# Kernel optimization log

Hardware: AMD Instinct MI355X
Metric: run time of the kernel (lower is better)

## Reference

```python
"""Hybrid bidirectional encoder block (Hymba-style parallel head groups).

One layer:  h = RMSNorm(x);  [q|k|v|u] = h @ W_in  (one combined input projection)
  head group A (half the mixing width, 8 heads x 64): 2-D neighbourhood attention over the
      token grid (row = t // 64, col = t % 64), window min(8, ROWS) x 16 clamped inside the grid,
      per-head QK RMS-norm, learned per-head relative-position bias over the 2-D offset.
  head group B (other half, 4 channel groups x 128): multi-scale centred mean pooling
      (windows 2/4/8/16, cumulative-sum form, border windows average valid positions only)
      minus the token, per-group linear map, learned per-channel scale.
  x = x + concat(A, B) @ W_out;   x = x + SwiGLU(RMSNorm(x)).
Inputs: x (BATCH, SEQ, D_MODEL) float32 plus per-layer parameters stacked on a leading DEPTH axis.
Output: (BATCH, SEQ, D_MODEL).
"""
import jax, jax.numpy as jnp
from jax import lax

D_MODEL = 1024
BATCH = 16
SEQ = 4096
DEPTH = 1

GRID_W = 64
NA_WIDTH = D_MODEL // 2
NA_HEADS = 8
NA_HEAD_DIM = NA_WIDTH // NA_HEADS
WIN_ROWS_MAX = 8
WIN_COLS = 16
POOL_WIDTH = D_MODEL - NA_WIDTH
POOL_WINDOWS = (2, 4, 8, 16)
POOL_GROUPS = len(POOL_WINDOWS)
POOL_GROUP_DIM = POOL_WIDTH // POOL_GROUPS
MIX_WIDTH = NA_WIDTH + POOL_WIDTH
IN_WIDTH = 3 * NA_WIDTH + POOL_WIDTH
D_FF = -(-8 * D_MODEL // (3 * 256)) * 256
EPS = 1e-6


def rms_norm(x, g):
    xf = x.astype(jnp.float32)
    y = xf * lax.rsqrt(jnp.mean(xf * xf, axis=-1, keepdims=True) + EPS)
    return (y * g.astype(jnp.float32)).astype(x.dtype)


def neighbourhood_attention(q, k, v, rpb):
    B, T, H, Dh = q.shape
    rows = T // GRID_W
    wr = min(WIN_ROWS_MAX, rows)
    q = q.reshape(B, rows, GRID_W, H, Dh)
    k = k.reshape(B, rows, GRID_W, H, Dh)
    v = v.reshape(B, rows, GRID_W, H, Dh)
    row_start = jnp.clip(jnp.arange(rows) - wr // 2, 0, rows - wr)
    cols = jnp.arange(GRID_W)
    col_idx = jnp.clip(cols - WIN_COLS // 2, 0, GRID_W - WIN_COLS)[:, None] + jnp.arange(WIN_COLS)
    col_rel = col_idx - cols[:, None] + (WIN_COLS - 1)
    rpb_cols = rpb.astype(jnp.float32)[:, :, col_rel]
    scale = Dh ** -0.5

    def one_row(r):
        rs = row_start[r]
        kb = lax.dynamic_slice_in_dim(k, rs, wr, axis=1)
        vb = lax.dynamic_slice_in_dim(v, rs, wr, axis=1)
        kg = kb[:, :, col_idx]
        vg = vb[:, :, col_idx]
        qr = lax.dynamic_index_in_dim(q, r, axis=1, keepdims=False)
        row_rel = rs + jnp.arange(wr) - r + (WIN_ROWS_MAX - 1)
        bias = jnp.transpose(rpb_cols[:, row_rel], (0, 2, 1, 3))
        s = jnp.einsum('bqhd,bwqkhd->bhqwk', qr, kg,
                       preferred_element_type=jnp.float32) * scale + bias[None]
        p = jax.nn.softmax(s.reshape(B, H, GRID_W, wr * WIN_COLS), axis=-1)
        p = p.reshape(B, H, GRID_W, wr, WIN_COLS).astype(v.dtype)
        return jnp.einsum('bhqwk,bwqkhd->bqhd', p, vg)

    out = lax.map(one_row, jnp.arange(rows))
    return jnp.moveaxis(out, 0, 1).reshape(B, T, H * Dh)


def multiscale_pool(u, w_pool, pool_scale):
    B, T, C = u.shape
    uf = u.astype(jnp.float32)
    csum = jnp.concatenate([jnp.zeros((B, 1, C), jnp.float32), jnp.cumsum(uf, axis=1)], axis=1)
    t = jnp.arange(T)
    outs = []
    for g, w in enumerate(POOL_WINDOWS):
        sl = slice(g * POOL_GROUP_DIM, (g + 1) * POOL_GROUP_DIM)
        lo = jnp.clip(t - w // 2, 0, T)
        hi = jnp.clip(t + w // 2, 0, T)
        cg = csum[:, :, sl]
        mean = (cg[:, hi] - cg[:, lo]) / (hi - lo).astype(jnp.float32)[:, None]
        outs.append(mean - uf[:, :, sl])
    d = jnp.stack(outs, axis=2).astype(u.dtype)
    y = jnp.einsum('btgc,gcd->btgd', d, w_pool).reshape(B, T, C)
    return y * pool_scale


def setup_inputs(seed: int = 0) -> dict:
    key = jax.random.key(seed)
    ks = jax.random.split(key, 14)
    f32 = jnp.float32
    nrm = lambda k, shape, fan_in: jax.random.normal(k, shape, f32) * fan_in ** -0.5
    gain = lambda k, shape: 1.0 + 0.02 * jax.random.normal(k, shape, f32)
    return {
        "x": jax.random.normal(ks[0], (BATCH, SEQ, D_MODEL), f32),
        "norm1_g": gain(ks[1], (DEPTH, D_MODEL)),
        "w_in": nrm(ks[2], (DEPTH, D_MODEL, IN_WIDTH), D_MODEL),
        "q_norm_g": gain(ks[3], (DEPTH, NA_HEAD_DIM)),
        "k_norm_g": gain(ks[4], (DEPTH, NA_HEAD_DIM)),
        "rpb": 0.1 * jax.random.normal(ks[5], (DEPTH, NA_HEADS, 2 * WIN_ROWS_MAX - 1, 2 * WIN_COLS - 1), f32),
        "w_pool": nrm(ks[6], (DEPTH, POOL_GROUPS, POOL_GROUP_DIM, POOL_GROUP_DIM), POOL_GROUP_DIM),
        "pool_scale": gain(ks[7], (DEPTH, POOL_WIDTH)),
        "w_out": nrm(ks[8], (DEPTH, MIX_WIDTH, D_MODEL), MIX_WIDTH),
        "norm2_g": gain(ks[9], (DEPTH, D_MODEL)),
        "w_gate": nrm(ks[10], (DEPTH, D_MODEL, D_FF), D_MODEL),
        "w_up": nrm(ks[11], (DEPTH, D_MODEL, D_FF), D_MODEL),
        "w_down": nrm(ks[12], (DEPTH, D_FF, D_MODEL), D_FF),
    }


def reference(x, norm1_g, w_in, q_norm_g, k_norm_g, rpb, w_pool, pool_scale, w_out,
              norm2_g, w_gate, w_up, w_down):
    B, T, _ = x.shape
    for l in range(DEPTH):
        h = rms_norm(x, norm1_g[l])
        proj = h @ w_in[l]
        q = proj[..., :NA_WIDTH].reshape(B, T, NA_HEADS, NA_HEAD_DIM)
        k = proj[..., NA_WIDTH:2 * NA_WIDTH].reshape(B, T, NA_HEADS, NA_HEAD_DIM)
        v = proj[..., 2 * NA_WIDTH:3 * NA_WIDTH].reshape(B, T, NA_HEADS, NA_HEAD_DIM)
        u = proj[..., 3 * NA_WIDTH:]
        q = rms_norm(q, q_norm_g[l])
        k = rms_norm(k, k_norm_g[l])
        a = neighbourhood_attention(q, k, v, rpb[l])
        p = multiscale_pool(u, w_pool[l], pool_scale[l])
        x = x + jnp.concatenate([a, p], axis=-1) @ w_out[l]
        h2 = rms_norm(x, norm2_g[l])
        x = x + (jax.nn.silu(h2 @ w_gate[l]) * (h2 @ w_up[l])) @ w_down[l]
    return x
```

## Files before the change

kernel.hip:

```cpp
#include <hip/hip_runtime.h>
#include <cstdio>
#include <cstdint>

#define LAS __attribute__((address_space(3)))
#define GAS __attribute__((address_space(1)))
typedef unsigned short bf16_t;
typedef short bf16x8 __attribute__((ext_vector_type(8)));
typedef short s16x4 __attribute__((ext_vector_type(4)));
typedef float f32x4 __attribute__((ext_vector_type(4)));
typedef float f32x2 __attribute__((ext_vector_type(2)));
typedef unsigned u32x4 __attribute__((ext_vector_type(4)));
typedef unsigned u32x2 __attribute__((ext_vector_type(2)));

constexpr int BATCH = 16, SEQ = 4096, D = 1024, M = BATCH * SEQ;
constexpr int NA = 512, NHEAD = 8, HD = 64, NIN = 2048, FF = 2816, NGU = 2 * FF;
constexpr float EPS = 1e-6f;
constexpr float LOG2E = 1.4426950408889634f;

__host__ __device__ __forceinline__ size_t tl_off(int row, int k, int K) { return ((((size_t)(row >> 4) * (size_t)(K >> 5)) + (size_t)(k >> 5)) << 9) + (size_t)((row & 15) * 32 + (k & 31)); }

__device__ __forceinline__ unsigned cvt_pk_bf16(float lo, float hi) { unsigned r; asm volatile("v_cvt_pk_bf16_f32 %0, %1, %2" : "=v"(r) : "v"(lo), "v"(hi)); return r; }

namespace pg8 {
constexpr int BM = 256, BK = 64, HALF = 128, HTB = HALF * BK * 2, STAGE_BYTES = 8 * HTB, NXCD = 8, WGM = 8;

__host__ __device__ __forceinline__ int lds_byte(int r, int c) { const int st = (r >> 4) * 2 + (c >> 5), rr = r & 15, cc = c & 31, ob = rr * 64 + cc * 2; return st * 1024 + (ob ^ (((ob >> 9) & 1) << 5)); }
__host__ __device__ __forceinline__ void stage_rc(int b, int& R, int& C) { const int st = b / 1024, sb = b % 1024, swz = sb ^ (((sb >> 9) & 1) << 5); R = (st >> 1) * 16 + swz / 64; C = (st & 1) * 32 + (swz % 64) / 2; }
__host__ __device__ __forceinline__ int perm32(int rho) { const int n = rho >> 4, i = rho & 15; return 8 * (i >> 2) + 4 * n + (i & 3); }

struct Unit { int pm, pn; };
struct Gemm { const bf16_t* A; const bf16_t* Bt; int M, N, K; };

struct StaticOrder {
    int nM, nN, nwg, G, c;
    __host__ __device__ void init(int M_, int N_, int G_, int c_) { nM = M_ / BM; nN = N_ / BM; nwg = nM * nN; G = G_; c = c_; }
    __host__ __device__ bool next(int i, Unit& u) const {
        const long L = (long)i * G + c; if (L >= nwg) return false;
        int wgid = (int)L; { const int q = nwg / NXCD, r = nwg % NXCD, xcd = wgid % NXCD, off = wgid / NXCD; wgid = (xcd < r ? xcd * (q + 1) : r * (q + 1) + (xcd - r) * q) + off; }
        const int nig = WGM * nN, gid = wgid / nig, fm = gid * WGM, gsz = (nM - fm) < WGM ? (nM - fm) : WGM;
        u.pm = fm + ((wgid % nig) % gsz); u.pn = (wgid % nig) / gsz; return true;
    }
    __device__ __forceinline__ void a_ready(const Unit&) const {}
    __device__ __forceinline__ void done(const Unit&) const {}
};

struct RevOrder : StaticOrder {
    __host__ __device__ bool next(int i, Unit& u) const { const bool ok = StaticOrder::next(i, u); if (ok) u.pm = nM - 1 - u.pm; return ok; }
};


struct EpiIn {
    static constexpr bool PERM = true, AFTER_DRAIN = false;
    bf16_t* QKVZ; const LAS float* gl;
    __device__ __forceinline__ void operator()(const f32x4 (&acc)[2][2][4][2], const Unit& u, int wr, int wc, int fr, int fq) const {
        const int kind = u.pn >> 1;
        const int row0 = u.pm * BM + wr * 64 + fr;
        const int head = 4 * (u.pn & 1) + wc; const size_t rstride = kind < 3 ? HD : NA;
        bf16_t* base = QKVZ + (size_t)kind * ((size_t)M * NA) + 8 * fq
                     + (kind < 3 ? ((size_t)((row0 >> 12) * NHEAD + head) * SEQ + (row0 & (SEQ - 1))) * HD : (size_t)row0 * NA + head * HD);
        if (kind < 2) {
            const LAS float* g = gl + 64 * kind + 8 * fq;
            f32x4 gv[2][2];
#pragma unroll
            for (int bj = 0; bj < 2; ++bj)
#pragma unroll
                for (int n = 0; n < 2; ++n) gv[bj][n] = *(const LAS f32x4*)(g + 32 * bj + 4 * n);
            float ss[8];
#pragma unroll
            for (int i = 0; i < 8; ++i) { const int ai = i >> 2, m = i & 3; float a = 0.f;
#pragma unroll
                for (int bj = 0; bj < 2; ++bj)
#pragma unroll
                    for (int n = 0; n < 2; ++n) { const f32x4 v = acc[ai][bj][m][n]; a += (v[0] * v[0] + v[1] * v[1]) + (v[2] * v[2] + v[3] * v[3]); }
                ss[i] = a; }
#pragma unroll
            for (int i = 0; i < 8; ++i) ss[i] += __shfl_xor(ss[i], 16);
#pragma unroll
            for (int i = 0; i < 8; ++i) ss[i] += __shfl_xor(ss[i], 32);
#pragma unroll
            for (int i = 0; i < 8; ++i) { const int ai = i >> 2, m = i & 3;
                bf16_t* rowp = base + (size_t)(ai * HALF + m * 16) * rstride;
                const float r = __builtin_amdgcn_rsqf(ss[i] * (1.0f / 64.0f) + EPS);
#pragma unroll
                for (int bj = 0; bj < 2; ++bj) {
                    const f32x4 v0 = acc[ai][bj][m][0] * r * gv[bj][0], v1 = acc[ai][bj][m][1] * r * gv[bj][1];
                    u32x4 w; w.x = cvt_pk_bf16(v0[0], v0[1]); w.y = cvt_pk_bf16(v0[2], v0[3]); w.z = cvt_pk_bf16(v1[0], v1[1]); w.w = cvt_pk_bf16(v1[2], v1[3]);
                    *(u32x4*)(rowp + bj * 32) = w; }
            }
        } else {
#pragma unroll
            for (int ai = 0; ai < 2; ++ai)
#pragma unroll
                for (int m = 0; m < 4; ++m) {
                    bf16_t* rowp = base + (size_t)(ai * HALF + m * 16) * rstride;
#pragma unroll
                    for (int bj = 0; bj < 2; ++bj) {
                        const f32x4 v0 = acc[ai][bj][m][0], v1 = acc[ai][bj][m][1];
                        u32x4 w; w.x = cvt_pk_bf16(v0[0], v0[1]); w.y = cvt_pk_bf16(v0[2], v0[3]); w.z = cvt_pk_bf16(v1[0], v1[1]); w.w = cvt_pk_bf16(v1[2], v1[3]);
                        *(u32x4*)(rowp + bj * 32) = w; }
                }
        }
    }
};

struct EpiOut {
    static constexpr bool PERM = true, AFTER_DRAIN = false;
    const bf16_t* XN; const float* rrow; const float* g1; bf16_t* XB; float* ss;
    __device__ __forceinline__ void operator()(const f32x4 (&acc)[2][2][4][2], const Unit& u, int wr, int wc, int fr, int fq) const {
        const int row0 = u.pm * BM + wr * 64 + fr, col0 = u.pn * BM + wc * 32 + 8 * fq;
        const size_t off0 = (size_t)row0 * D + col0;
        const bf16_t* __restrict__ xp = XN + tl_off(row0, col0, D); bf16_t* __restrict__ bp = XB + tl_off(row0, col0, D);
        f32x4 gi[2][2];
#pragma unroll
        for (int bj = 0; bj < 2; ++bj)
#pragma unroll
            for (int n = 0; n < 2; ++n) { const f32x4 gv = *(const f32x4*)(g1 + col0 + bj * HALF + 4 * n);
                gi[bj][n] = (f32x4){__builtin_amdgcn_rcpf(gv[0]), __builtin_amdgcn_rcpf(gv[1]), __builtin_amdgcn_rcpf(gv[2]), __builtin_amdgcn_rcpf(gv[3])}; }
        u32x4 xa[8][2]; float rr[8], part[8];
#pragma unroll
        for (int i = 0; i < 8; ++i) rr[i] = rrow[row0 + (i >> 2) * HALF + (i & 3) * 16];
#define EO_LOAD(i) do { const size_t o_ = (size_t)((((i) >> 2) * 8 + ((i) & 3)) * (D / 32)) * 512; xa[i][0] = *(const u32x4*)(xp + o_); xa[i][1] = *(const u32x4*)(xp + o_ + 4 * 512); } while (0)
        EO_LOAD(0); EO_LOAD(1); EO_LOAD(2); EO_LOAD(3);
        asm volatile("" ::: "memory");
#pragma unroll
        for (int i = 0; i < 8; ++i) { const int ai = i >> 2, m = i & 3; const size_t o_ = (size_t)(ai * HALF + m * 16) * D; float p = 0.f;
#pragma unroll
            for (int bj = 0; bj < 2; ++bj) { const u32x4 w_ = xa[i][bj];
                const f32x4 x0 = {__builtin_bit_cast(float, w_.x << 16), __builtin_bit_cast(float, w_.x & 0xffff0000u), __builtin_bit_cast(float, w_.y << 16), __builtin_bit_cast(float, w_.y & 0xffff0000u)};
                const f32x4 x1 = {__builtin_bit_cast(float, w_.z << 16), __builtin_bit_cast(float, w_.z & 0xffff0000u), __builtin_bit_cast(float, w_.w << 16), __builtin_bit_cast(float, w_.w & 0xffff0000u)};
                const f32x4 v0 = acc[ai][bj][m][0] + x0 * (gi[bj][0] * rr[i]), v1 = acc[ai][bj][m][1] + x1 * (gi[bj][1] * rr[i]);
                u32x4 w; w.x = cvt_pk_bf16(v0[0], v0[1]); w.y = cvt_pk_bf16(v0[2], v0[3]); w.z = cvt_pk_bf16(v1[0], v1[1]); w.w = cvt_pk_bf16(v1[2], v1[3]);
                *(u32x4*)(bp + (size_t)((ai * 8 + m) * (D / 32) + 4 * bj) * 512) = w;
                p += (v0[0] * v0[0] + v0[1] * v0[1]) + (v0[2] * v0[2] + v0[3] * v0[3]) + (v1[0] * v1[0] + v1[1] * v1[1]) + (v1[2] * v1[2] + v1[3] * v1[3]); }
            part[i] = p;
            if (i + 4 < 8) { EO_LOAD((i + 4) & 7); }
            asm volatile("" ::: "memory"); }
#undef EO_LOAD
#pragma unroll
        for (int i = 0; i < 8; ++i) part[i] += __shfl_xor(part[i], 16);
#pragma unroll
        for (int i = 0; i < 8; ++i) part[i] += __shfl_xor(part[i], 32);
        if (fq == 0) {
#pragma unroll
            for (int i = 0; i < 8; ++i) atomicAdd(ss + row0 + (i >> 2) * HALF + (i & 3) * 16, part[i]);
        }
    }
};

struct EpiGU {
    static constexpr bool PERM = true, AFTER_DRAIN = false;
    bf16_t* ACT; const float* ss;
    __device__ __forceinline__ void operator()(const f32x4 (&acc)[2][2][4][2], const Unit& u, int wr, int wc, int fr, int fq) const {
        const int row0 = u.pm * BM + wr * 64 + fr, col0 = u.pn * HALF + wc * 32 + 8 * fq;
        float sv[8];
#pragma unroll
        for (int i = 0; i < 8; ++i) sv[i] = ss[row0 + (i >> 2) * HALF + (i & 3) * 16];
        asm volatile("" ::: "memory");
#pragma unroll
        for (int i = 0; i < 8; ++i) { const int ai = i >> 2, m = i & 3;
            const float rstd = __builtin_amdgcn_rsqf(sv[i] * (1.0f / (float)D) + EPS), ne = -LOG2E * rstd, r2 = rstd * rstd;
            unsigned w[4];
#pragma unroll
            for (int n = 0; n < 2; ++n)
#pragma unroll
                for (int h = 0; h < 2; ++h) {
                    const f32x2 g = {acc[ai][0][m][n][2 * h], acc[ai][0][m][n][2 * h + 1]}, up = {acc[ai][1][m][n][2 * h], acc[ai][1][m][n][2 * h + 1]};
                    const f32x2 t = g * ne; f32x2 e; e.x = __builtin_amdgcn_exp2f(t.x); e.y = __builtin_amdgcn_exp2f(t.y);
                    const f32x2 d = e + 1.0f; f32x2 r; r.x = __builtin_amdgcn_rcpf(d.x); r.y = __builtin_amdgcn_rcpf(d.y);
                    const f32x2 a = (g * up) * (r * r2);
                    w[2 * n + h] = cvt_pk_bf16(a.x, a.y); }
            *(u32x4*)(ACT + tl_off(row0 + ai * HALF + m * 16, col0, FF)) = (u32x4){w[0], w[1], w[2], w[3]};
        }
    }
};

struct EpiDown {
    static constexpr bool PERM = true, AFTER_DRAIN = false;
    const bf16_t* XB; float* out;
    __device__ __forceinline__ void operator()(const f32x4 (&acc)[2][2][4][2], const Unit& u, int wr, int wc, int fr, int fq) const {
        const int row0 = u.pm * BM + wr * 64 + fr, col0 = u.pn * BM + wc * 32 + 8 * fq;
        const size_t off0 = (size_t)row0 * D + col0;
        const bf16_t* __restrict__ bp = XB + tl_off(row0, col0, D); float* __restrict__ op = out + off0;
        u32x4 xa[8][2];
#define ED_LOAD(i) do { const size_t o_ = (size_t)((((i) >> 2) * 8 + ((i) & 3)) * (D / 32)) * 512; xa[i][0] = *(const u32x4*)(bp + o_); xa[i][1] = *(const u32x4*)(bp + o_ + 4 * 512); } while (0)
        ED_LOAD(0); ED_LOAD(1); ED_LOAD(2); ED_LOAD(3);
        asm volatile("" ::: "memory");
#pragma unroll
        for (int i = 0; i < 8; ++i) { const int ai = i >> 2, m = i & 3; const size_t o_ = (size_t)(ai * HALF + m * 16) * D;
#pragma unroll
            for (int bj = 0; bj < 2; ++bj) { const u32x4 w = xa[i][bj];
                const f32x4 r0 = {__builtin_bit_cast(float, w.x << 16), __builtin_bit_cast(float, w.x & 0xffff0000u), __builtin_bit_cast(float, w.y << 16), __builtin_bit_cast(float, w.y & 0xffff0000u)};
                const f32x4 r1 = {__builtin_bit_cast(float, w.z << 16), __builtin_bit_cast(float, w.z & 0xffff0000u), __builtin_bit_cast(float, w.w << 16), __builtin_bit_cast(float, w.w & 0xffff0000u)};
                *(f32x4*)(op + o_ + bj * HALF) = acc[ai][bj][m][0] + r0; *(f32x4*)(op + o_ + bj * HALF + 4) = acc[ai][bj][m][1] + r1; }
            if (i + 4 < 8) { ED_LOAD((i + 4) & 7); }
            asm volatile("" ::: "memory"); }
#undef ED_LOAD
    }
};

template <class Epi, class Sched, bool ALIGN_EPI = false, bool SP2 = false, bool A_TILED = true>
__device__ __forceinline__ void gemm_phase(LAS unsigned char* lds, const Gemm g, const Sched& S, const Epi& E) {
    const int tid = threadIdx.x, wid = __builtin_amdgcn_readfirstlane(tid >> 6), lane = tid & 63, wr = wid >> 2, wc = wid & 3, fr = lane & 15, fq = lane >> 4;
    const int K = g.K, nt = K / BK;
    unsigned voffA[2], voffB[2];
#pragma unroll
    for (int i = 0; i < 2; ++i) { int R, C; stage_rc(tid * 16 + i * 8192, R, C); const int Rb = Epi::PERM ? ((R & ~31) + perm32(R & 31)) : R;
        voffA[i] = A_TILED ? (unsigned)tl_off(R, C, K) * 2u : (unsigned)(R * K + C) * 2u; voffB[i] = (unsigned)tl_off(Rb, C, K) * 2u; }
    const size_t kstepA = A_TILED ? (size_t)2048 : (size_t)(BK * 2), kstepB = 2048;
    const size_t hstep = (size_t)HALF * K * 2;
    const size_t tstep = 2 * hstep;
    const unsigned ldsw = (unsigned)wid * 1024u;
    const int aoff = lds_byte(wr * 64 + fr, fq * 8), boff = lds_byte(wc * 32 + fr, fq * 8);
#define PG8_SA(b, h) (((b) * 2 + (h)) * HTB)
#define PG8_SB(b, h) ((4 + (b) * 2 + (h)) * HTB)
#define PG8_STAGE(bufoff, gbase, voff) do { _Pragma("unroll") for (int _i = 0; _i < 2; ++_i) \
        __builtin_amdgcn_global_load_lds((const unsigned*)((const char*)(gbase) + (voff)[_i]), (LAS unsigned*)(lds + (bufoff) + ldsw + _i * 8192), 16, 0, 0); } while (0)
#define PG8_LDA(dst, b, h) do { _Pragma("unroll") for (int m = 0; m < 4; ++m) _Pragma("unroll") for (int k = 0; k < 2; ++k) dst[m][k] = *(const LAS bf16x8*)(lds + PG8_SA(b, h) + aoff + m * 2048 + k * 1024); } while (0)
#define PG8_LDB(dst, b, h) do { _Pragma("unroll") for (int n = 0; n < 2; ++n) _Pragma("unroll") for (int k = 0; k < 2; ++k) dst[n][k] = *(const LAS bf16x8*)(lds + PG8_SB(b, h) + boff + n * 2048 + k * 1024); } while (0)
#define PG8_MMA(ai, bj, At, Bt) do { __builtin_amdgcn_s_setprio(1); _Pragma("unroll") for (int m = 0; m < 4; ++m) _Pragma("unroll") for (int n = 0; n < 2; ++n) _Pragma("unroll") for (int k = 0; k < 2; ++k) \
        acc[ai][bj][m][n] = __builtin_amdgcn_mfma_f32_16x16x32_bf16(Bt[n][k], At[m][k], acc[ai][bj][m][n], 0, 0, 0); __builtin_amdgcn_s_setprio(0); } while (0)
#define PG8_WAIT_V(n) asm volatile("s_waitcnt vmcnt(" #n ")" ::: "memory")
#define PG8_WAIT_L(n) asm volatile("s_waitcnt lgkmcnt(" #n ")" ::: "memory")
#define PG8_BAR __builtin_amdgcn_s_barrier()
#define PG8_SCHED __builtin_amdgcn_sched_barrier(0)
    Unit cur, nxt; int ui = 0;
    if (!S.next(0, cur)) return;
    f32x4 acc[2][2][4][2];
#pragma unroll
    for (int a = 0; a < 2; ++a)
#pragma unroll
        for (int b = 0; b < 2; ++b)
#pragma unroll
            for (int m = 0; m < 4; ++m)
#pragma unroll
                for (int n = 0; n < 2; ++n) acc[a][b][m][n] = (f32x4){0.f, 0.f, 0.f, 0.f};
    bf16x8 At[4][2], B0[2][2], B1[2][2];
    const char* cA = (const char*)g.A + (size_t)cur.pm * tstep; const char* cB = (const char*)g.Bt + (size_t)cur.pn * tstep;
    S.a_ready(cur);
    if constexpr (SP2) {
        PG8_STAGE(PG8_SB(0, 0), cB, voffB); PG8_STAGE(PG8_SB(0, 1), cB + hstep, voffB); PG8_STAGE(PG8_SA(0, 0), cA, voffA); PG8_STAGE(PG8_SA(0, 1), cA + hstep, voffA);
        if (wr == 1) PG8_BAR;
        PG8_WAIT_V(2); PG8_BAR;
        PG8_STAGE(PG8_SB(1, 0), cB + kstepB, voffB); PG8_STAGE(PG8_SA(1, 0), cA + kstepA, voffA); PG8_STAGE(PG8_SB(1, 1), cB + hstep + kstepB, voffB);
        PG8_WAIT_V(6); PG8_BAR;
    } else {
        PG8_STAGE(PG8_SB(0, 0), cB, voffB); PG8_STAGE(PG8_SA(0, 0), cA, voffA); PG8_STAGE(PG8_SB(0, 1), cB + hstep, voffB); PG8_STAGE(PG8_SA(0, 1), cA + hstep, voffA);
        if (wr == 1) PG8_BAR;
        PG8_WAIT_V(4); PG8_BAR;
        PG8_STAGE(PG8_SB(1, 0), cB + kstepB, voffB); PG8_STAGE(PG8_SA(1, 0), cA + kstepA, voffA); PG8_STAGE(PG8_SB(1, 1), cB + hstep + kstepB, voffB);
        PG8_WAIT_V(6); PG8_BAR;
    }
    for (;;) {
        const bool has_next = S.next(ui + 1, nxt);
        const char* nA = has_next ? (const char*)g.A + (size_t)nxt.pm * tstep : cA; const char* nB = has_next ? (const char*)g.Bt + (size_t)nxt.pn * tstep : cB;
        for (int t = 0; t < nt; t += 2) {
            const bool last = (t == nt - 2);
            const char* a1 = cA + (size_t)(t + 1) * kstepA;
            const char* a2 = last ? nA : cA + (size_t)(t + 2) * kstepA; const char* b2 = last ? nB : cB + (size_t)(t + 2) * kstepB;
            const char* a3 = a2 + kstepA; const char* b3 = b2 + kstepB;
            if (last && has_next) S.a_ready(nxt);
            if constexpr (SP2) {
            PG8_LDB(B0, 0, 0); PG8_LDB(B1, 0, 1); PG8_SCHED; PG8_LDA(At, 0, 0); PG8_STAGE(PG8_SA(1, 1), a1 + hstep, voffA);
            PG8_WAIT_V(8); PG8_WAIT_L(0); PG8_BAR; PG8_MMA(0, 0, At, B0); PG8_MMA(0, 1, At, B1); PG8_BAR; PG8_SCHED;
            PG8_LDA(At, 0, 1); PG8_STAGE(PG8_SB(0, 0), b2, voffB); PG8_STAGE(PG8_SB(0, 1), b2 + hstep, voffB); PG8_STAGE(PG8_SA(0, 0), a2, voffA);
            PG8_WAIT_V(8); PG8_WAIT_L(0); PG8_BAR; PG8_MMA(1, 0, At, B0); PG8_MMA(1, 1, At, B1); PG8_BAR; PG8_SCHED;
            PG8_LDB(B0, 1, 0); PG8_LDB(B1, 1, 1); PG8_SCHED; PG8_LDA(At, 1, 0); PG8_STAGE(PG8_SA(0, 1), a2 + hstep, voffA);
            PG8_WAIT_V(8); PG8_WAIT_L(0); PG8_BAR; PG8_MMA(0, 0, At, B0); PG8_MMA(0, 1, At, B1); PG8_BAR; PG8_SCHED;
            PG8_LDA(At, 1, 1); PG8_STAGE(PG8_SB(1, 0), b3, voffB); PG8_STAGE(PG8_SB(1, 1), b3 + hstep, voffB); PG8_STAGE(PG8_SA(1, 0), a3, voffA);
            PG8_WAIT_V(8); PG8_WAIT_L(0); PG8_BAR; PG8_MMA(1, 0, At, B0); PG8_MMA(1, 1, At, B1); PG8_BAR; PG8_SCHED;
            } else {
            PG8_LDB(B0, 0, 0); PG8_SCHED; PG8_LDA(At, 0, 0); PG8_STAGE(PG8_SA(1, 1), a1 + hstep, voffA);
            PG8_WAIT_L(8); PG8_BAR; PG8_WAIT_L(0); PG8_MMA(0, 0, At, B0); PG8_BAR; PG8_SCHED;
            PG8_LDB(B1, 0, 1); PG8_STAGE(PG8_SB(0, 0), b2, voffB);
            PG8_BAR; PG8_WAIT_L(0); PG8_MMA(0, 1, At, B1); PG8_BAR;
            PG8_LDA(At, 0, 1); PG8_STAGE(PG8_SA(0, 0), a2, voffA);
            PG8_BAR; PG8_WAIT_L(0); PG8_MMA(1, 0, At, B0); PG8_BAR; PG8_SCHED;
            PG8_STAGE(PG8_SB(0, 1), b2 + hstep, voffB);
            PG8_WAIT_V(6); PG8_BAR; PG8_MMA(1, 1, At, B1); PG8_BAR;
            PG8_LDB(B0, 1, 0); PG8_SCHED; PG8_LDA(At, 1, 0); PG8_STAGE(PG8_SA(0, 1), a2 + hstep, voffA);
            PG8_WAIT_L(8); PG8_BAR; PG8_WAIT_L(0); PG8_MMA(0, 0, At, B0); PG8_BAR; PG8_SCHED;
            PG8_LDB(B1, 1, 1); PG8_STAGE(PG8_SB(1, 0), b3, voffB);
            PG8_BAR; PG8_WAIT_L(0); PG8_MMA(0, 1, At, B1); PG8_BAR;
            PG8_LDA(At, 1, 1); PG8_STAGE(PG8_SA(1, 0), a3, voffA);
            PG8_BAR; PG8_WAIT_L(0); PG8_MMA(1, 0, At, B0); PG8_BAR; PG8_SCHED;
            PG8_STAGE(PG8_SB(1, 1), b3 + hstep, voffB);
            PG8_WAIT_V(6); PG8_BAR; PG8_MMA(1, 1, At, B1); PG8_BAR;
            }
        }
        if constexpr (ALIGN_EPI) { if (wr == 0) PG8_BAR; }
        if constexpr (!Epi::AFTER_DRAIN) { E(acc, cur, wr, wc, fr, fq); S.done(cur); }
        if (!has_next) break;
#pragma unroll
        for (int a = 0; a < 2; ++a)
#pragma unroll
            for (int b = 0; b < 2; ++b)
#pragma unroll
                for (int m = 0; m < 4; ++m)
#pragma unroll
                    for (int n = 0; n < 2; ++n) acc[a][b][m][n] = (f32x4){0.f, 0.f, 0.f, 0.f};
        cur = nxt; cA = nA; cB = nB; ++ui;
        if constexpr (ALIGN_EPI) { if (wr == 1) PG8_BAR; }
    }
    PG8_WAIT_V(0);
    if constexpr (!ALIGN_EPI) { if (wr == 0) PG8_BAR; }
    PG8_BAR;
#undef PG8_SA
#undef PG8_SB
#undef PG8_STAGE
#undef PG8_LDA
#undef PG8_LDB
#undef PG8_MMA
#undef PG8_WAIT_V
#undef PG8_WAIT_L
#undef PG8_BAR
#undef PG8_SCHED
}
}

constexpr int NWAVES = 8;
#ifndef MK_N_LAUNCHES
#define MK_N_LAUNCHES 1
#endif
constexpr int N_LAUNCHES = MK_N_LAUNCHES;
constexpr int PER_PHASE = 6;
#ifndef PG8_SP2
#define PG8_SP2 true
#endif

constexpr size_t MiB = 1u << 20;
constexpr size_t WS_CTL = 0, CTL_ZERO_BYTES = 1 * MiB;
constexpr size_t WS_WIN = 2 * MiB;
constexpr size_t WS_WOUT = 6 * MiB;
constexpr size_t WS_WGU = 8 * MiB;
constexpr size_t WS_WDN = 20 * MiB;
constexpr size_t WS_XN = 32 * MiB;
constexpr size_t WS_QKVZ = 160 * MiB;
constexpr size_t WS_ACT = 416 * MiB;
constexpr size_t WS_XB = 768 * MiB;
constexpr size_t WS_END = 896 * MiB;
static_assert(WS_WGU + (size_t)NGU * D * 2 <= WS_WDN && WS_WDN + (size_t)D * FF * 2 <= WS_XN && WS_ACT + (size_t)M * FF * 2 <= WS_END, "d_ws map");
constexpr int CW_BAR = 4096;
constexpr int CW_SS = 65536;
static_assert((size_t)(CW_SS + 2 * M) * 4 <= CTL_ZERO_BYTES, "ss, rrow inside the control region");

constexpr int RING_OFF = 0, RING_BYTES = 131072;
constexpr int LDSCTL_OFF = 157696, MISC_OFF = LDSCTL_OFF + 320;
constexpr int LDS_GAIN_OFF = LDSCTL_OFF + 512;
constexpr int LDS_BYTES = 163840;

typedef GAS unsigned gu32;
#define RLX_AGENT __ATOMIC_RELAXED, __HIP_MEMORY_SCOPE_AGENT
#define LDS_WAIT() asm volatile("s_waitcnt lgkmcnt(0)" ::: "memory")
__device__ __forceinline__ unsigned f2bf(float f) { unsigned u = __builtin_bit_cast(unsigned, f); return (u + 0x7fffu + ((u >> 16) & 1u)) >> 16; }
__device__ __forceinline__ unsigned pk2(float lo, float hi) { return f2bf(lo) | (f2bf(hi) << 16); }
__device__ __forceinline__ float bflo(unsigned w) { return __builtin_bit_cast(float, w << 16); }
__device__ __forceinline__ float bfhi(unsigned w) { return __builtin_bit_cast(float, w & 0xffff0000u); }

#define XB_TMO      128
#define XB_XCNT(j)  (256  + 64 * (j))
#define XB_XSUB(j)  (1280 + 64 * (j))
#define XB_XGEN(j)  (2304 + 64 * (j))
#define XB_TOP      3328
#define XB_TOPGEN   3392
#define XCD_BAR_WORDS 3456
#define XB_SPIN_CAP (1u << 18)

__device__ __forceinline__ unsigned xb_ld(unsigned* p)              { return __hip_atomic_load(p, __ATOMIC_RELAXED, __HIP_MEMORY_SCOPE_AGENT); }
__device__ __forceinline__ unsigned xb_add(unsigned* p, unsigned v) { return __hip_atomic_fetch_add(p, v, __ATOMIC_RELAXED, __HIP_MEMORY_SCOPE_AGENT); }
__device__ __forceinline__ unsigned xb_xcc_id() { return (unsigned)__builtin_amdgcn_s_getreg((3 << 11) | 20) & 0xFu; }
#define XB_SPIN(cond, bar) do { unsigned _sp = 0; while (cond) { __builtin_amdgcn_s_sleep(1); \
    if ((++_sp & 255u) == 0u) { if (xb_ld(&(bar)[XB_TMO])) break; if (_sp > XB_SPIN_CAP) { atomicAdd(&(bar)[XB_TMO], 1u); break; } } } } while (0)

struct XcdBarrier { unsigned* bar; unsigned x; volatile LAS unsigned* st; };

__device__ __forceinline__ XcdBarrier xcd_barrier_post(unsigned* bar, volatile LAS unsigned* st) {
    XcdBarrier b; b.bar = bar; b.x = xb_xcc_id(); b.st = st;
    if (threadIdx.x == 0) (void)xb_add(&bar[XB_XCNT(b.x)], 1u);
    return b;
}
__device__ __forceinline__ void xcd_barrier_complete(unsigned* bar, unsigned x, unsigned& nloc, unsigned& nx) {
    const unsigned G = gridDim.x * gridDim.y * gridDim.z;
    unsigned sum, cnt, mine, sp = 0u;
    for (;;) {
        sum = 0u; cnt = 0u; mine = 0u;
#pragma unroll
        for (unsigned j = 0; j < 16; ++j) { const unsigned c = xb_ld(&bar[XB_XCNT(j)]); sum += c; cnt += (c > 0u) ? 1u : 0u; mine = (j == x) ? c : mine; }
        if (sum == G) break;
        __builtin_amdgcn_s_sleep(1);
        if ((++sp & 255u) == 0u) { if (xb_ld(&bar[XB_TMO])) break; if (sp > XB_SPIN_CAP) { atomicAdd(&bar[XB_TMO], 1u); break; } }
    }
    nloc = mine > 0u ? mine : 1u; nx = cnt > 0u ? cnt : 1u;
}
__device__ __forceinline__ void xcd_barrier(const XcdBarrier& b) {
    asm volatile("s_waitcnt vmcnt(0)" ::: "memory");
    __syncthreads();
    if (threadIdx.x == 0) {
        unsigned* bar = b.bar;
        __builtin_amdgcn_s_waitcnt(0);
        unsigned nloc = b.st[0], nx = b.st[1];
        if (nloc == 0u) { xcd_barrier_complete(bar, b.x, nloc, nx); b.st[0] = nloc; b.st[1] = nx; }
        const unsigned old = xb_add(&bar[XB_XSUB(b.x)], 1u);
        const unsigned gen = old / nloc;
        if (old + 1u == (gen + 1u) * nloc) {
            __builtin_amdgcn_fence(__ATOMIC_RELEASE, "agent");
            asm volatile("s_waitcnt vmcnt(0)" ::: "memory");
            const unsigned og = xb_add(&bar[XB_TOP], 1u);
            const unsigned tg = og / nx;
            if (og + 1u == (tg + 1u) * nx) xb_add(&bar[XB_TOPGEN], 1u);
            else XB_SPIN(xb_ld(&bar[XB_TOPGEN]) == tg, bar);
            __builtin_amdgcn_fence(__ATOMIC_ACQUIRE, "agent");
            xb_add(&bar[XB_XGEN(b.x)], 1u);
            asm volatile("s_waitcnt vmcnt(0)" ::: "memory");
        } else {
            XB_SPIN(xb_ld(&bar[XB_XGEN(b.x)]) == gen, bar);
            __builtin_amdgcn_fence(__ATOMIC_ACQUIRE, "agent");
            asm volatile("s_waitcnt vmcnt(0)" ::: "memory");
        }
    }
    __syncthreads();
}

struct Frame {
    LAS unsigned char* lds;
    volatile LAS unsigned* MISC;
    gu32* ctl;
    int tid, lane, wave;
    int vcu, G;
    const float *x, *g1, *w_in, *gq, *gk, *rpb, *w_pool, *pscale, *w_out, *g2, *w_gate, *w_up, *w_down;
    float* out;
    bf16_t *Win_t, *Wout_t, *Wgu_t, *Wdn_t;
    bf16_t *XN, *QKVZ, *XB, *ACT;
    float* ss; float* rrow; bf16_t* MIX;
};

__device__ __forceinline__ float wave_sum(float v) {
#pragma unroll
    for (int o = 1; o < 64; o <<= 1) v += __shfl_xor(v, o);
    return v;
}

__device__ __forceinline__ void p0_tile_out(bf16_t* WT, int K, int drow0, int k0, LAS float* scr, int lane) {
    LDS_WAIT(); asm volatile("" ::: "memory");
    const int c = lane & 7;
#pragma unroll
    for (int j = 0; j < 4; ++j) { const int n = (lane >> 3) + 8 * j; const LAS float* s = scr + (8 * c) * 33 + n;
        u32x4 o; o.x = pk2(s[0 * 33], s[1 * 33]); o.y = pk2(s[2 * 33], s[3 * 33]); o.z = pk2(s[4 * 33], s[5 * 33]); o.w = pk2(s[6 * 33], s[7 * 33]);
        *(GAS u32x4*)(WT + tl_off(drow0 + n, k0 + 8 * c, K)) = o; }
    LDS_WAIT(); asm volatile("" ::: "memory");
}
__device__ __forceinline__ void p0_transpose_item(const float* W, int ldw, int K, int k0, int n0, const float* gkv, bf16_t* WT, int drow0, LAS float* scr, int lane) {
#pragma unroll
    for (int i = 0; i < 32; ++i) { const int kk = 2 * i + (lane >> 5); float v = W[(size_t)(k0 + kk) * ldw + n0 + (lane & 31)]; if (gkv) v *= gkv[k0 + kk]; scr[kk * 33 + (lane & 31)] = v; }
    p0_tile_out(WT, K, drow0, k0, scr, lane);
}
__device__ __forceinline__ void p0_fold_item(const float* w_in, const float* w_pool, const float* pscale, int k0, int n0z, bf16_t* WT, int drow0, int lane) {
    const int n = lane & 31, kh = lane >> 5, g = n0z >> 7, d = (n0z & 127) + n;
    float acc[4] = {0.f, 0.f, 0.f, 0.f};
    const float* wrow = w_in + (size_t)(k0 + 4 * kh) * NIN + 3 * NA + 128 * g;
    const float* wp = w_pool + (size_t)g * 128 * 128 + d;
#pragma unroll 8
    for (int c4 = 0; c4 < 32; ++c4) {
        const float p0 = wp[(4 * c4 + 0) * 128], p1 = wp[(4 * c4 + 1) * 128], p2 = wp[(4 * c4 + 2) * 128], p3 = wp[(4 * c4 + 3) * 128];
#pragma unroll
        for (int i = 0; i < 4; ++i) { const f32x4 w = *(const f32x4*)(wrow + (size_t)i * NIN + 4 * c4); acc[i] += (w[0] * p0 + w[1] * p1) + (w[2] * p2 + w[3] * p3); }
    }
    const float ps = pscale[n0z + n];
    float hi[4];
#pragma unroll
    for (int i = 0; i < 4; ++i) { acc[i] *= ps; hi[i] = __shfl(acc[i], (lane + 32) & 63); }
    if (lane < 32) { u32x4 o; o.x = pk2(acc[0], acc[1]); o.y = pk2(acc[2], acc[3]); o.z = pk2(hi[0], hi[1]); o.w = pk2(hi[2], hi[3]);
        *(GAS u32x4*)(WT + tl_off(drow0 + n, k0, D)) = o; }
}
__device__ __forceinline__ int win_drow(int n0) { const int pn = n0 >> 8, c = n0 & 255; return 256 * pn + 128 * ((c >> 5) & 1) + 32 * (c >> 6); }

template <int R> __device__ __forceinline__ void rms_rows(const float* x, const f32x4 (&gg)[4], bf16_t* XN, float* rrow, int m0, int lane) {
    f32x4 v[R][4]; float s[R];
#pragma unroll
    for (int r = 0; r < R; ++r) { const GAS f32x4* xr = (const GAS f32x4*)(x + (size_t)(m0 + r) * D) + lane;
#pragma unroll
        for (int j = 0; j < 4; ++j) v[r][j] = xr[64 * j]; }
#pragma unroll
    for (int r = 0; r < R; ++r) { float a = 0.f;
#pragma unroll
        for (int j = 0; j < 4; ++j) a += (v[r][j].x * v[r][j].x + v[r][j].y * v[r][j].y) + (v[r][j].z * v[r][j].z + v[r][j].w * v[r][j].w);
        s[r] = a; }
#pragma unroll
    for (int o = 1; o < 64; o <<= 1) {
#pragma unroll
        for (int r = 0; r < R; ++r) s[r] += __shfl_xor(s[r], o); }
#pragma unroll
    for (int r = 0; r < R; ++r) { const float ms = s[r] * (1.f / D) + EPS, rstd = __builtin_amdgcn_rsqf(ms);
        if (lane == 0) rrow[m0 + r] = ms * rstd;
        bf16_t* orow = XN + tl_off(m0 + r, 4 * lane, D);
#pragma unroll
        for (int j = 0; j < 4; ++j) *(GAS unsigned long long*)(orow + (size_t)j * 8 * 512) = (unsigned long long)pk2(v[r][j].x * rstd * gg[j].x, v[r][j].y * rstd * gg[j].y) | ((unsigned long long)pk2(v[r][j].z * rstd * gg[j].z, v[r][j].w * rstd * gg[j].w) << 32); }
}

struct P0Item { const float* W; const float* gk; bf16_t* WT; int ldw, K, k0, n0, drow0; };
__device__ __forceinline__ void p0_prologue(Frame& F) {
    LAS float* scr = (LAS float*)(F.lds + RING_OFF + F.wave * 16384);
    const int gw = F.vcu * NWAVES + F.wave, NGW = F.G * NWAVES, lane = F.lane;
    constexpr int KB = D / 64;
    constexpr int I_QKV = KB * (3 * NA / 32), I_O = KB * (D / 32), I_G = KB * (FF / 32), I_DN = (FF / 64) * (D / 32);
    constexpr int NITEMS = I_QKV + I_O + 2 * I_G + I_DN;
    for (int it = gw; it < (D / 8) * (NA / 32); it += NGW) { const int nb = it & 15, kb = it >> 4; p0_fold_item(F.w_in, F.w_pool, F.pscale, 8 * kb, 32 * nb, F.Win_t, win_drow(3 * NA + 32 * nb), lane); }
    f32x4 gg[4];
#pragma unroll
    for (int j = 0; j < 4; ++j) gg[j] = *((const f32x4*)F.g1 + lane + 64 * j);
    const int RPW = (M + F.G - 1) / F.G, rbeg = F.vcu * RPW, rend = (rbeg + RPW) < M ? (rbeg + RPW) : M, nb8 = (rend - rbeg) / 8;
    volatile LAS unsigned* tick = F.MISC + 16;
    int it = gw; bool rows_left = true;
    while (it < NITEMS || rows_left) {
        const bool has_item = it < NITEMS; P0Item I{};
        if (has_item) {
            int r = it;
            if (r < I_QKV) { const int nb = r % (3 * NA / 32), kb = r / (3 * NA / 32); I = P0Item{F.w_in, nullptr, F.Win_t, NIN, D, 64 * kb, 32 * nb, win_drow(32 * nb)}; }
            else if ((r -= I_QKV) < I_O) { const int nb = r % (D / 32), kb = r / (D / 32); I = P0Item{F.w_out, nullptr, F.Wout_t, D, D, 64 * kb, 32 * nb, 32 * nb}; }
            else if ((r -= I_O) < 2 * I_G) { const int up = r >= I_G; if (up) r -= I_G; const int nb = r % (FF / 32), kb = r / (FF / 32), n0 = 32 * nb;
                I = P0Item{up ? F.w_up : F.w_gate, F.g2, F.Wgu_t, FF, D, 64 * kb, n0, 256 * (n0 >> 7) + (n0 & 127) + 128 * up}; }
            else { r -= 2 * I_G; const int nb = r % (D / 32), kb = r / (D / 32); I = P0Item{F.w_down, nullptr, F.Wdn_t, D, FF, 64 * kb, 32 * nb, 32 * nb}; }
        }
        float wv[32];
        if (has_item) {
#pragma unroll
            for (int i = 0; i < 32; ++i) { const int kk = 2 * i + (lane >> 5); wv[i] = I.W[(size_t)(I.k0 + kk) * I.ldw + I.n0 + (lane & 31)]; }
        }
        int m0 = 0;
        if (rows_left) { unsigned t = 0; if (lane == 0) t = __hip_atomic_fetch_add((LAS unsigned*)tick, 1u, __ATOMIC_RELAXED, __HIP_MEMORY_SCOPE_WORKGROUP);
            t = __builtin_amdgcn_readfirstlane(t); rows_left = (int)t < nb8; m0 = rbeg + 8 * (int)t; }
        f32x4 v[8][4];
        if (rows_left) {
#pragma unroll
            for (int r = 0; r < 8; ++r) { const GAS f32x4* xr = (const GAS f32x4*)(F.x + (size_t)(m0 + r) * D) + lane;
#pragma unroll
                for (int j = 0; j < 4; ++j) v[r][j] = xr[64 * j]; }
        }
        if (has_item) {
            if (I.gk) {
#pragma unroll
                for (int i = 0; i < 32; ++i) wv[i] *= I.gk[I.k0 + 2 * i + (lane >> 5)];
            }
#pragma unroll
            for (int i = 0; i < 32; ++i) scr[(2 * i + (lane >> 5)) * 33 + (lane & 31)] = wv[i];
            p0_tile_out(I.WT, I.K, I.drow0, I.k0, scr, lane);
        }
        if (rows_left) {
            float s[8];
#pragma unroll
            for (int r = 0; r < 8; ++r) { float a = 0.f;
#pragma unroll
                for (int j = 0; j < 4; ++j) a += (v[r][j].x * v[r][j].x + v[r][j].y * v[r][j].y) + (v[r][j].z * v[r][j].z + v[r][j].w * v[r][j].w);
                s[r] = a; }
#pragma unroll
            for (int o = 1; o < 64; o <<= 1) {
#pragma unroll
                for (int r = 0; r < 8; ++r) s[r] += __shfl_xor(s[r], o); }
#pragma unroll
            for (int r = 0; r < 8; ++r) { const float ms = s[r] * (1.f / D) + EPS, rstd = __builtin_amdgcn_rsqf(ms);
                if (lane == 0) F.rrow[m0 + r] = ms * rstd;
                bf16_t* orow = F.XN + tl_off(m0 + r, 4 * lane, D);
#pragma unroll
                for (int j = 0; j < 4; ++j) *(GAS unsigned long long*)(orow + (size_t)j * 8 * 512) = (unsigned long long)pk2(v[r][j].x * rstd * gg[j].x, v[r][j].y * rstd * gg[j].y) | ((unsigned long long)pk2(v[r][j].z * rstd * gg[j].z, v[r][j].w * rstd * gg[j].w) << 32); }
        }
        it += NGW;
    }
    if (F.wave == 0) for (int m = rbeg + 8 * nb8; m < rend; ++m) rms_rows<1>(F.x, gg, F.XN, F.rrow, m, lane);
}

constexpr int AT_IMG = 15 * 40 * 128;
constexpr int AT_A = 0;
constexpr int AT_B = AT_IMG;
constexpr int AT_TAB = 2 * AT_IMG;
static_assert(AT_TAB + 15 * 64 * 4 <= LDSCTL_OFF, "attention LDS map");
__device__ __forceinline__ int rs_of(int r) { int v = r - 4; v = v < 0 ? 0 : v; return v > 56 ? 56 : v; }

struct AttnUnit { int b, h, jh, r0, krow_lo, nrows; };
__device__ __forceinline__ AttnUnit attn_decode(int un) {
    AttnUnit u; const int bh = un >> 4, rc = (un >> 1) & 7; u.jh = un & 1; u.b = bh >> 3; u.h = bh & 7;
    u.r0 = 8 * rc; u.krow_lo = rs_of(u.r0); u.nrows = rs_of(u.r0 + 7) + 8 - u.krow_lo;
    return u;
}
__device__ __forceinline__ void glds16(const void* gsrc, unsigned lds_dst) { unsigned keep;
    asm volatile("s_mov_b32 %0, m0\n\ts_mov_b32 m0, %2\n\ts_nop 0\n\tglobal_load_lds_dwordx4 %1, off\n\ts_mov_b32 m0, %0" : "=&s"(keep) : "v"(gsrc), "s"(lds_dst) : "memory"); }
#define ATT_WAIT_BAR() do { asm volatile("s_waitcnt vmcnt(0) lgkmcnt(0)" ::: "memory"); __builtin_amdgcn_s_barrier(); asm volatile("" ::: "memory"); } while (0)
template <int KIND> __device__ __forceinline__ void attn_dma(unsigned dst, const bf16_t* src, const AttnUnit& u, int wid, int lane) {
    const int np = u.nrows * 5;
    const char* base = (const char*)(src + ((size_t)(u.b * NHEAD + u.h) * SEQ + u.krow_lo * 64 + 24 * u.jh) * HD);
#pragma unroll
    for (int it = 0; it < 10; ++it) {
        const int pi = it * 8 + wid;
        if (pi < np) {
            const int w = (pi * 205) >> 10, p = pi - 5 * w, c = 8 * p + (lane >> 3);
            const int sw = (KIND == 0) ? (((c >> 1) & 1) | (((c >> 3) & 3) << 1)) : ((((c >> 1) & 1) << 1) | (((c >> 3) & 1) << 2));
            const int ch = (lane & 7) ^ sw;
            const char* gp = base + (w * 64 + c) * (HD * 2) + ch * 16;
            glds16(gp, (unsigned)__builtin_amdgcn_readfirstlane(dst + pi * 1024));
        }
    }
}

__device__ __forceinline__ void p2_attention(Frame& F, const bf16_t* Qg, const bf16_t* Kg, const bf16_t* Vg, bf16_t* MIX) {
    const int lane = F.lane, wid = F.wave;
    LAS unsigned char* lds = F.lds;
    const unsigned lds0 = (unsigned)(size_t)F.lds;
    const int q = lane & 15, g = lane >> 4;
    constexpr int NUNITS = BATCH * NHEAD * 16, UW = 8;
    for (int uidx = F.vcu * UW; uidx < NUNITS; uidx += F.G * UW) {
        const int h = (uidx >> 4) & 7;
        __syncthreads();
        {   LAS float* tab = (LAS float*)(lds + AT_TAB);
            for (int i = F.tid; i < 15 * 64; i += NWAVES * 64) { const int rr = i >> 6, cc = (i & 63) - 16; tab[i] = (cc >= 0 && cc < 31) ? F.rpb[h * 465 + rr * 31 + cc] * LOG2E : 0.f; } }
        AttnUnit u = attn_decode(uidx);
        attn_dma<0>(lds0 + AT_A, Kg, u, wid, lane);
        bf16x8 qf[2][2];
#pragma unroll
        for (int jb = 0; jb < 2; ++jb) { const bf16_t* qp = Qg + ((size_t)(u.b * NHEAD + u.h) * SEQ + (u.r0 + wid) * 64 + 32 * u.jh + 16 * jb + q) * HD + 8 * g; qf[jb][0] = *(const bf16x8*)qp; qf[jb][1] = *(const bf16x8*)(qp + 32); }
        ATT_WAIT_BAR();
        for (int ui = 0; ui < UW; ++ui) {
            asm volatile("" : "+v"(qf[0][0]), "+v"(qf[0][1]), "+v"(qf[1][0]), "+v"(qf[1][1]));
            attn_dma<1>(lds0 + AT_B, Vg, u, wid, lane);
            const int r = u.r0 + wid, rs = rs_of(r), wbase = rs - u.krow_lo;
            u32x4 pw[2][8]; float il[2];
#pragma unroll
            for (int jb = 0; jb < 2; ++jb) {
                const int o = 8 * jb, kcol0 = 24 * u.jh + o, cq = 32 * u.jh + 16 * jb + q;
                int cs = cq - 8; cs = cs < 0 ? 0 : cs; cs = cs > 48 ? 48 : cs;
                f32x4 sc[8][2];
                {
                    const int fk = ((q >> 1) & 1) | (((jb + (q >> 2)) & 3) << 1), x0 = g ^ fk;
                    const LAS unsigned char* ka = lds + AT_A + (wbase * 40 + o + 8 * (q >> 2) + (q & 3)) * 128;
                    const LAS unsigned char* k0p = ka + x0 * 16;
                    const LAS unsigned char* k1p = ka + (x0 ^ 4) * 16;
#pragma unroll
                    for (int wl = 0; wl < 8; ++wl)
#pragma unroll
                        for (int blk = 0; blk < 2; ++blk) {
                            const bf16x8 k0 = *(const LAS bf16x8*)(k0p + wl * 5120 + blk * 512), k1 = *(const LAS bf16x8*)(k1p + wl * 5120 + blk * 512);
                            f32x4 a = (f32x4){0.f, 0.f, 0.f, 0.f};
                            a = __builtin_amdgcn_mfma_f32_16x16x32_bf16(k0, qf[jb][0], a, 0, 0, 0);
                            a = __builtin_amdgcn_mfma_f32_16x16x32_bf16(k1, qf[jb][1], a, 0, 0, 0);
                            sc[wl][blk] = a;
                        }
                }
                const LAS float* tab = (const LAS float*)(lds + AT_TAB) + (rs - r + 7) * 64 + 16 + (kcol0 - cq + 15) + 8 * g;
                const int voff = kcol0 + 8 * g - cs;
                float mx = -INFINITY;
#pragma unroll
                for (int wl = 0; wl < 8; ++wl)
#pragma unroll
                    for (int blk = 0; blk < 2; ++blk)
#pragma unroll
                        for (int e = 0; e < 4; ++e) {
                            const int ep = 4 * blk + e;
                            float s_ = sc[wl][blk][e] + tab[wl * 64 + ep];
                            s_ = ((unsigned)(voff + ep) < 16u) ? s_ : -INFINITY;
                            sc[wl][blk][e] = s_; mx = fmaxf(mx, s_);
                        }
                mx = fmaxf(mx, __shfl_xor(mx, 16)); mx = fmaxf(mx, __shfl_xor(mx, 32));
                float l = 0.f;
#pragma unroll
                for (int wl = 0; wl < 8; ++wl) {
                    float p[8];
#pragma unroll
                    for (int blk = 0; blk < 2; ++blk)
#pragma unroll
                        for (int e = 0; e < 4; ++e) { p[4 * blk + e] = __builtin_amdgcn_exp2f(sc[wl][blk][e] - mx); l += p[4 * blk + e]; }
                    pw[jb][wl].x = cvt_pk_bf16(p[0], p[1]); pw[jb][wl].y = cvt_pk_bf16(p[2], p[3]); pw[jb][wl].z = cvt_pk_bf16(p[4], p[5]); pw[jb][wl].w = cvt_pk_bf16(p[6], p[7]);
                }
                l += __shfl_xor(l, 16); l += __shfl_xor(l, 32);
                il[jb] = __builtin_amdgcn_rcpf(l);
            }
            ATT_WAIT_BAR();
            AttnUnit un = u; bf16x8 nq[2][2];
#pragma unroll
            for (int jb = 0; jb < 2; ++jb) { nq[jb][0] = qf[jb][0]; nq[jb][1] = qf[jb][1]; }
            if (ui < UW - 1) {
                un = attn_decode(uidx + ui + 1);
                attn_dma<0>(lds0 + AT_A, Kg, un, wid, lane);
#pragma unroll
                for (int jb = 0; jb < 2; ++jb) { const bf16_t* qp = Qg + ((size_t)(un.b * NHEAD + un.h) * SEQ + (un.r0 + wid) * 64 + 32 * un.jh + 16 * jb + q) * HD + 8 * g; nq[jb][0] = *(const bf16x8*)qp; nq[jb][1] = *(const bf16x8*)(qp + 32); }
            }
#pragma unroll
            for (int jb = 0; jb < 2; ++jb) {
                const int o = 8 * jb, cq = 32 * u.jh + 16 * jb + q;
                f32x4 ov[4];
#pragma unroll
                for (int n = 0; n < 4; ++n) ov[n] = (f32x4){0.f, 0.f, 0.f, 0.f};
                {
                    const int qr = q >> 2, p = lane & 3;
                    const int fv = (((qr >> 1) & 1) << 1) | (((jb + g) & 1) << 2);
                    const LAS unsigned char* vb = lds + AT_B + (wbase * 40 + o + 8 * g + qr) * 128 + (p >> 1) * 16 + (p & 1) * 8;
                    const LAS unsigned char* vn[4];
#pragma unroll
                    for (int n = 0; n < 4; ++n) vn[n] = vb + ((2 * n) ^ fv) * 16;
#pragma unroll
                    for (int wl = 0; wl < 8; ++wl) {
                        const bf16x8 pf = __builtin_bit_cast(bf16x8, pw[jb][wl]);
#pragma unroll
                        for (int n = 0; n < 4; ++n) {
                            const s16x4 lo = __builtin_bit_cast(s16x4, __builtin_amdgcn_ds_read_tr16_b64_v4i16((LAS s16x4*)(vn[n] + wl * 5120)));
                            const s16x4 hi = __builtin_bit_cast(s16x4, __builtin_amdgcn_ds_read_tr16_b64_v4i16((LAS s16x4*)(vn[n] + wl * 5120 + 512)));
                            const bf16x8 vf = (bf16x8){lo[0], lo[1], lo[2], lo[3], hi[0], hi[1], hi[2], hi[3]};
                            ov[n] = __builtin_amdgcn_mfma_f32_16x16x32_bf16(vf, pf, ov[n], 0, 0, 0);
                        }
                    }
                }
                bf16_t* op = MIX + tl_off(u.b * SEQ + r * 64 + cq, u.h * HD + 4 * g, D);
#pragma unroll
                for (int n = 0; n < 4; ++n) { u32x2 w; w.x = cvt_pk_bf16(ov[n][0] * il[jb], ov[n][1] * il[jb]); w.y = cvt_pk_bf16(ov[n][2] * il[jb], ov[n][3] * il[jb]); *(u32x2*)(op + (n >> 1) * 512 + (n & 1) * 16) = w; }
            }
            ATT_WAIT_BAR();
            u = un;
#pragma unroll
            for (int jb = 0; jb < 2; ++jb) { qf[jb][0] = nq[jb][0]; qf[jb][1] = nq[jb][1]; }
        }
    }
}

__device__ __forceinline__ void up8(const u32x4 w, float (&v)[8]) {
    v[0] = bflo(w.x); v[1] = bfhi(w.x); v[2] = bflo(w.y); v[3] = bfhi(w.y); v[4] = bflo(w.z); v[5] = bfhi(w.z); v[6] = bflo(w.w); v[7] = bfhi(w.w);
}
__device__ __forceinline__ void pool_run(const bf16_t* __restrict__ Zg, bf16_t* __restrict__ MIX, int gw, int lane) {
    const int tb = 32 * gw, b = tb >> 12, t0 = tb & (SEQ - 1);
    const int half = 1 << (lane >> 4);
    const bf16_t* zb = Zg + (size_t)(b * SEQ) * NA + 8 * lane;
    bf16_t* ob = MIX + tl_off(b * SEQ, NA + 8 * lane, D);
    float S[8];
#pragma unroll
    for (int e = 0; e < 8; ++e) S[e] = 0.f;
    {   u32x4 w[16];
#pragma unroll
        for (int d = 0; d < 16; ++d) { int i = t0 + d - 8; i = i < 0 ? 0 : i; i = i > SEQ - 1 ? SEQ - 1 : i; w[d] = *(const u32x4*)(zb + (size_t)i * NA); }
#pragma unroll
        for (int d = 0; d < 16; ++d) { const int dd = d - 8, i = t0 + dd; const float mk = (dd >= -half && dd < half && i >= 0 && i < SEQ) ? 1.f : 0.f; float v[8]; up8(w[d], v);
#pragma unroll
            for (int e = 0; e < 8; ++e) S[e] += mk * v[e]; } }
    for (int c = 0; c < 4; ++c) {
        u32x4 zt[8], za[8], zs[8];
#pragma unroll
        for (int k = 0; k < 8; ++k) { const int t = t0 + 8 * c + k; int ia = t + half, is = t - half; ia = ia > SEQ - 1 ? SEQ - 1 : ia; is = is < 0 ? 0 : is;
            zt[k] = *(const u32x4*)(zb + (size_t)t * NA); za[k] = *(const u32x4*)(zb + (size_t)ia * NA); zs[k] = *(const u32x4*)(zb + (size_t)is * NA); }
#pragma unroll
        for (int k = 0; k < 8; ++k) { const int t = t0 + 8 * c + k;
            const int lo = (t - half) < 0 ? 0 : (t - half), hi = (t + half) > SEQ ? SEQ : (t + half);
            const float inv = 1.0f / (float)(hi - lo);
            float v[8]; up8(zt[k], v);
            u32x4 w;
            w.x = cvt_pk_bf16(S[0] * inv - v[0], S[1] * inv - v[1]); w.y = cvt_pk_bf16(S[2] * inv - v[2], S[3] * inv - v[3]);
            w.z = cvt_pk_bf16(S[4] * inv - v[4], S[5] * inv - v[5]); w.w = cvt_pk_bf16(S[6] * inv - v[6], S[7] * inv - v[7]);
            *(u32x4*)(ob + (size_t)(t >> 4) * (D / 32) * 512 + (t & 15) * 32) = w;
            const float ma = (t + half < SEQ) ? 1.f : 0.f, ms = (t - half >= 0) ? 1.f : 0.f;
            float a[8], s[8]; up8(za[k], a); up8(zs[k], s);
#pragma unroll
            for (int e = 0; e < 8; ++e) S[e] += ma * a[e] - ms * s[e]; }
    }
}

__device__ __forceinline__ void p2_mixer(Frame& F) {
    const bf16_t* Qg = F.QKVZ; const bf16_t* Kg = F.QKVZ + (size_t)M * NA; const bf16_t* Vg = F.QKVZ + 2 * (size_t)M * NA; const bf16_t* Zg = F.QKVZ + 3 * (size_t)M * NA;
    bf16_t* MIX = F.MIX;
    for (int gw = F.vcu * NWAVES + F.wave; gw < M / 32; gw += F.G * NWAVES) pool_run(Zg, MIX, gw, F.lane);
    p2_attention(F, Qg, Kg, Vg, MIX);
    __syncthreads();
}

struct Args { const float* in[13]; float* out; unsigned char* ws; int ph_lo, ph_hi, li, pad; };
__global__ void __launch_bounds__(NWAVES * 64, 2) fwd_megakernel(Args args) {
    extern __shared__ __attribute__((aligned(16))) unsigned char lds[];
    Frame F;
    F.lds = (LAS unsigned char*)lds;
    F.MISC = (volatile LAS unsigned*)(F.lds + MISC_OFF);
    F.tid = threadIdx.x; F.lane = F.tid & 63; F.wave = __builtin_amdgcn_readfirstlane(F.tid >> 6);
    F.G = gridDim.x; { const int bx = blockIdx.x; F.vcu = (F.G % 8 == 0) ? (bx % 8) * (F.G / 8) + bx / 8 : bx; }
    unsigned char* ws = args.ws;
    F.ctl = (gu32*)(ws + WS_CTL);
    F.x = args.in[0]; F.g1 = args.in[1]; F.w_in = args.in[2]; F.gq = args.in[3]; F.gk = args.in[4]; F.rpb = args.in[5]; F.w_pool = args.in[6];
    F.pscale = args.in[7]; F.w_out = args.in[8]; F.g2 = args.in[9]; F.w_gate = args.in[10]; F.w_up = args.in[11]; F.w_down = args.in[12]; F.out = args.out;
    F.Win_t = (bf16_t*)(ws + WS_WIN); F.Wout_t = (bf16_t*)(ws + WS_WOUT); F.Wgu_t = (bf16_t*)(ws + WS_WGU); F.Wdn_t = (bf16_t*)(ws + WS_WDN);
    F.XN = (bf16_t*)(ws + WS_XN); F.QKVZ = (bf16_t*)(ws + WS_QKVZ); F.XB = (bf16_t*)(ws + WS_XB); F.ACT = (bf16_t*)(ws + WS_ACT);
    F.ss = (float*)(ws + WS_CTL) + CW_SS; F.rrow = (float*)(ws + WS_CTL) + CW_SS + M; F.MIX = (bf16_t*)(ws + WS_ACT);
    for (int u = F.tid; u < (LDS_BYTES - LDSCTL_OFF) / 4; u += NWAVES * 64) ((LAS unsigned*)(F.lds + LDSCTL_OFF))[u] = 0u;
    __syncthreads();
    XcdBarrier bar; bar.bar = (unsigned*)(F.ctl + CW_BAR); bar.x = 0; bar.st = nullptr;
    if (N_LAUNCHES != PER_PHASE) bar = xcd_barrier_post((unsigned*)(F.ctl + CW_BAR), F.MISC + 8);
#define GRID_BAR() do { if (N_LAUNCHES != PER_PHASE) xcd_barrier(bar); } while (0)
    const int lo = args.ph_lo, hi = args.ph_hi;
#define IN(k) (lo <= (k) && (k) < hi)
#define BOTH(k) (IN(k) && IN((k) + 1))

    if (IN(0)) { p0_prologue(F); if (BOTH(0)) GRID_BAR(); }

    if (IN(1)) {
        pg8::Gemm g{F.XN, F.Win_t, M, NIN, D}; pg8::StaticOrder S; S.init(M, NIN, F.G, (int)blockIdx.x);
        { LAS float* gl = (LAS float*)(F.lds + LDS_GAIN_OFF);
          if (F.tid < 64) gl[F.tid] = F.gq[F.tid] * (0.125f * LOG2E); else if (F.tid < 128) gl[F.tid] = F.gk[F.tid - 64];
          __syncthreads(); }
        pg8::EpiIn E{F.QKVZ, (const LAS float*)(F.lds + LDS_GAIN_OFF)};
        pg8::gemm_phase<pg8::EpiIn, pg8::StaticOrder, true, PG8_SP2>(F.lds + RING_OFF, g, S, E);
        if (BOTH(1)) GRID_BAR();
    }

    if (IN(2)) { p2_mixer(F); if (BOTH(2)) GRID_BAR(); }

    if (IN(3)) {
        pg8::Gemm g{F.MIX, F.Wout_t, M, D, D}; pg8::StaticOrder S; S.init(M, D, F.G, (int)blockIdx.x);
        pg8::EpiOut E{F.XN, F.rrow, F.g1, F.XB, F.ss};
        pg8::gemm_phase<pg8::EpiOut, pg8::StaticOrder, true, PG8_SP2>(F.lds + RING_OFF, g, S, E);
        if (BOTH(3)) GRID_BAR();
    }

    if (IN(4)) {
        pg8::Gemm g{F.XB, F.Wgu_t, M, NGU, D}; pg8::RevOrder S; S.init(M, NGU, F.G, (int)blockIdx.x);
        pg8::EpiGU E{F.ACT, F.ss};
        pg8::gemm_phase<pg8::EpiGU, pg8::RevOrder, true, PG8_SP2>(F.lds + RING_OFF, g, S, E);
        if (BOTH(4)) GRID_BAR();
    }

    if (IN(5)) {
        pg8::Gemm g{F.ACT, F.Wdn_t, M, D, FF}; pg8::StaticOrder S; S.init(M, D, F.G, (int)blockIdx.x);
        pg8::EpiDown E{F.XB, F.out};
        pg8::gemm_phase<pg8::EpiDown, pg8::StaticOrder, true, PG8_SP2>(F.lds + RING_OFF, g, S, E);
    }
#undef IN
#undef BOTH
#undef GRID_BAR
}

extern "C" void kernel_launch(void* const* d_in, const int* in_sizes, int n_in, void* d_out, int out_size, void* d_ws, size_t ws_size, hipStream_t stream) {
    static int grid = 0;
    if (grid == 0) {
        if (n_in != 13 || in_sizes[0] != M * D || out_size != M * D || ws_size < WS_END) { fprintf(stderr, "kernel_launch: unexpected shapes (n_in %d, in0 %d, out %d, ws %zu); nothing launched\n", n_in, n_in > 0 ? in_sizes[0] : -1, out_size, ws_size); grid = -1; return; }
        int dev = 0, cus = 0, per_cu = 0;
        if (hipGetDevice(&dev) != hipSuccess || hipDeviceGetAttribute(&cus, hipDeviceAttributeMultiprocessorCount, dev) != hipSuccess) { fprintf(stderr, "kernel_launch: device query failed\n"); grid = -1; return; }
        if (hipFuncSetAttribute((const void*)fwd_megakernel, hipFuncAttributeMaxDynamicSharedMemorySize, LDS_BYTES) != hipSuccess) { fprintf(stderr, "kernel_launch: hipFuncSetAttribute failed\n"); grid = -1; return; }
        if (hipOccupancyMaxActiveBlocksPerMultiprocessor(&per_cu, (const void*)fwd_megakernel, NWAVES * 64, LDS_BYTES) != hipSuccess || per_cu < 1) {
            fprintf(stderr, "kernel_launch: occupancy query reports %d workgroups per CU; nothing launched\n", per_cu); (void)hipGetLastError(); grid = -1; return; }
        (void)hipGetLastError();
        grid = cus;
    }
    if (grid < 0) return;
    if (hipMemsetAsync((char*)d_ws + WS_CTL, 0, CTL_ZERO_BYTES, stream) != hipSuccess) { fprintf(stderr, "kernel_launch: hipMemsetAsync failed\n"); return; }
    Args a{};
    for (int i = 0; i < 13; ++i) a.in[i] = (const float*)d_in[i];
    a.out = (float*)d_out; a.ws = (unsigned char*)d_ws;
    for (int li = 0; li < N_LAUNCHES; ++li) {
        a.ph_lo = (N_LAUNCHES == PER_PHASE) ? li : 0; a.ph_hi = (N_LAUNCHES == PER_PHASE) ? li + 1 : PER_PHASE; a.li = li;
        hipLaunchKernelGGL(fwd_megakernel, dim3(grid), dim3(NWAVES * 64), LDS_BYTES, stream, a);
        const hipError_t le = hipPeekAtLastError();
        if (le != hipSuccess) { fprintf(stderr, "kernel_launch: launch %d failed: %s\n", li, hipGetErrorName(le)); break; }
    }
}
```

Baseline: 1.462 ms.

## Use FP8 scaled MFMA for QKV projection and attention half of output projection

Quantises the normalized activations and the Q/K/V part of W_in to FP8 with power-of-two scales. The QKV projection then runs on the scaled 16x16x128 FP8 MFMA, and the U columns stay in bf16 as a separate GEMM. The attention output is written in FP8 into a packed mixed buffer (K=768 bytes-equivalent), so the first part of the output projection's K loop uses FP8 MFMA and the pooling part stays bf16. This halves operand bandwidth and doubles MMA throughput on those parts, at the cost of extra FP8 writes in the prologue and reduced numerical precision.

```diff
diff --git a/kernel.hip b/kernel.hip
--- a/kernel.hip
+++ b/kernel.hip
@@ -11,6 +11,9 @@
 typedef float f32x2 __attribute__((ext_vector_type(2)));
 typedef unsigned u32x4 __attribute__((ext_vector_type(4)));
 typedef unsigned u32x2 __attribute__((ext_vector_type(2)));
+constexpr int KMIX = 768;
+typedef int i32x4 __attribute__((ext_vector_type(4)));
+typedef int i32x8 __attribute__((ext_vector_type(8)));
 
 constexpr int BATCH = 16, SEQ = 4096, D = 1024, M = BATCH * SEQ;
 constexpr int NA = 512, NHEAD = 8, HD = 64, NIN = 2048, FF = 2816, NGU = 2 * FF;
@@ -29,15 +32,15 @@
 __host__ __device__ __forceinline__ int perm32(int rho) { const int n = rho >> 4, i = rho & 15; return 8 * (i >> 2) + 4 * n + (i & 3); }
 
 struct Unit { int pm, pn; };
-struct Gemm { const bf16_t* A; const bf16_t* Bt; int M, N, K; };
+struct Gemm { const bf16_t* A; const bf16_t* Bt; int M, N, K; unsigned sw8 = 0x7f7f7f7fu, sa8 = 0x7f7f7f7fu; };
 
 struct StaticOrder {
-    int nM, nN, nwg, G, c;
-    __host__ __device__ void init(int M_, int N_, int G_, int c_) { nM = M_ / BM; nN = N_ / BM; nwg = nM * nN; G = G_; c = c_; }
+    int nM, nN, nwg, G, c, wgm;
+    __host__ __device__ void init(int M_, int N_, int G_, int c_, int wgm_ = WGM) { nM = M_ / BM; nN = N_ / BM; nwg = nM * nN; G = G_; c = c_; wgm = wgm_; }
     __host__ __device__ bool next(int i, Unit& u) const {
         const long L = (long)i * G + c; if (L >= nwg) return false;
         int wgid = (int)L; { const int q = nwg / NXCD, r = nwg % NXCD, xcd = wgid % NXCD, off = wgid / NXCD; wgid = (xcd < r ? xcd * (q + 1) : r * (q + 1) + (xcd - r) * q) + off; }
-        const int nig = WGM * nN, gid = wgid / nig, fm = gid * WGM, gsz = (nM - fm) < WGM ? (nM - fm) : WGM;
+        const int nig = wgm * nN, gid = wgid / nig, fm = gid * wgm, gsz = (nM - fm) < wgm ? (nM - fm) : wgm;
         u.pm = fm + ((wgid % nig) % gsz); u.pn = (wgid % nig) / gsz; return true;
     }
     __device__ __forceinline__ void a_ready(const Unit&) const {}
@@ -51,11 +54,11 @@
 
 struct EpiIn {
     static constexpr bool PERM = true, AFTER_DRAIN = false;
-    bf16_t* QKVZ; const LAS float* gl;
+    bf16_t* QKVZ; const LAS float* gl; int pn0;
     __device__ __forceinline__ void operator()(const f32x4 (&acc)[2][2][4][2], const Unit& u, int wr, int wc, int fr, int fq) const {
-        const int kind = u.pn >> 1;
+        const int pn = u.pn + pn0, kind = pn >> 1;
         const int row0 = u.pm * BM + wr * 64 + fr;
-        const int head = 4 * (u.pn & 1) + wc; const size_t rstride = kind < 3 ? HD : NA;
+        const int head = 4 * (pn & 1) + wc; const size_t rstride = kind < 3 ? HD : NA;
         bf16_t* base = QKVZ + (size_t)kind * ((size_t)M * NA) + 8 * fq
                      + (kind < 3 ? ((size_t)((row0 >> 12) * NHEAD + head) * SEQ + (row0 & (SEQ - 1))) * HD : (size_t)row0 * NA + head * HD);
         if (kind < 2) {
@@ -198,9 +201,12 @@
     }
 };
 
-template <class Epi, class Sched, bool ALIGN_EPI = false, bool SP2 = false, bool A_TILED = true>
+constexpr int ALL8 = 1 << 20;
+template <class Epi, class Sched, bool ALIGN_EPI = false, bool SP2 = false, bool A_TILED = true, int NT8 = 0>
 __device__ __forceinline__ void gemm_phase(LAS unsigned char* lds, const Gemm g, const Sched& S, const Epi& E) {
-    const int tid = threadIdx.x, wid = __builtin_amdgcn_readfirstlane(tid >> 6), lane = tid & 63, wr = wid >> 2, wc = wid & 3, fr = lane & 15, fq = lane >> 4;
+    static_assert(SP2, "only the two-MMA-blocks-per-barrier schedule is kept");
+    int tid_ = threadIdx.x; asm volatile("" : "+v"(tid_));
+    const int tid = tid_, wid = __builtin_amdgcn_readfirstlane(tid >> 6), lane = tid & 63, wr = wid >> 2, wc = wid & 3, fr = lane & 15, fq = lane >> 4;
     const int K = g.K, nt = K / BK;
     unsigned voffA[2], voffB[2];
 #pragma unroll
@@ -217,12 +223,18 @@
         __builtin_amdgcn_global_load_lds((const unsigned*)((const char*)(gbase) + (voff)[_i]), (LAS unsigned*)(lds + (bufoff) + ldsw + _i * 8192), 16, 0, 0); } while (0)
 #define PG8_LDA(dst, b, h) do { _Pragma("unroll") for (int m = 0; m < 4; ++m) _Pragma("unroll") for (int k = 0; k < 2; ++k) dst[m][k] = *(const LAS bf16x8*)(lds + PG8_SA(b, h) + aoff + m * 2048 + k * 1024); } while (0)
 #define PG8_LDB(dst, b, h) do { _Pragma("unroll") for (int n = 0; n < 2; ++n) _Pragma("unroll") for (int k = 0; k < 2; ++k) dst[n][k] = *(const LAS bf16x8*)(lds + PG8_SB(b, h) + boff + n * 2048 + k * 1024); } while (0)
-#define PG8_MMA(ai, bj, At, Bt) do { __builtin_amdgcn_s_setprio(1); _Pragma("unroll") for (int m = 0; m < 4; ++m) _Pragma("unroll") for (int n = 0; n < 2; ++n) _Pragma("unroll") for (int k = 0; k < 2; ++k) \
-        acc[ai][bj][m][n] = __builtin_amdgcn_mfma_f32_16x16x32_bf16(Bt[n][k], At[m][k], acc[ai][bj][m][n], 0, 0, 0); __builtin_amdgcn_s_setprio(0); } while (0)
+#define PG8_CAT8(lo, hi) __builtin_shufflevector(__builtin_bit_cast(i32x4, lo), __builtin_bit_cast(i32x4, hi), 0, 1, 2, 3, 4, 5, 6, 7)
+#define PG8_MMA(F8, ai, bj, At, Bt) do { __builtin_amdgcn_s_setprio(1); \
+        if constexpr (F8) { _Pragma("unroll") for (int m = 0; m < 4; ++m) _Pragma("unroll") for (int n = 0; n < 2; ++n) \
+            asm volatile("v_mfma_scale_f32_16x16x128_f8f6f4 %0, %1, %2, %0, %3, %4 op_sel_hi:[0,0,0]" : "+v"(acc[ai][bj][m][n]) : "v"(PG8_CAT8(Bt[n][0], Bt[n][1])), "v"(PG8_CAT8(At[m][0], At[m][1])), "v"(sc8w), "v"(sc8a)); } \
+        else { _Pragma("unroll") for (int m = 0; m < 4; ++m) _Pragma("unroll") for (int n = 0; n < 2; ++n) _Pragma("unroll") for (int k = 0; k < 2; ++k) \
+            acc[ai][bj][m][n] = __builtin_amdgcn_mfma_f32_16x16x32_bf16(Bt[n][k], At[m][k], acc[ai][bj][m][n], 0, 0, 0); } \
+        __builtin_amdgcn_s_setprio(0); } while (0)
 #define PG8_WAIT_V(n) asm volatile("s_waitcnt vmcnt(" #n ")" ::: "memory")
 #define PG8_WAIT_L(n) asm volatile("s_waitcnt lgkmcnt(" #n ")" ::: "memory")
 #define PG8_BAR __builtin_amdgcn_s_barrier()
 #define PG8_SCHED __builtin_amdgcn_sched_barrier(0)
+    const unsigned sc8w = g.sw8, sc8a = g.sa8;
     Unit cur, nxt; int ui = 0;
     if (!S.next(0, cur)) return;
     f32x4 acc[2][2][4][2];
@@ -237,56 +249,35 @@
     bf16x8 At[4][2], B0[2][2], B1[2][2];
     const char* cA = (const char*)g.A + (size_t)cur.pm * tstep; const char* cB = (const char*)g.Bt + (size_t)cur.pn * tstep;
     S.a_ready(cur);
-    if constexpr (SP2) {
-        PG8_STAGE(PG8_SB(0, 0), cB, voffB); PG8_STAGE(PG8_SB(0, 1), cB + hstep, voffB); PG8_STAGE(PG8_SA(0, 0), cA, voffA); PG8_STAGE(PG8_SA(0, 1), cA + hstep, voffA);
-        if (wr == 1) PG8_BAR;
-        PG8_WAIT_V(2); PG8_BAR;
-        PG8_STAGE(PG8_SB(1, 0), cB + kstepB, voffB); PG8_STAGE(PG8_SA(1, 0), cA + kstepA, voffA); PG8_STAGE(PG8_SB(1, 1), cB + hstep + kstepB, voffB);
-        PG8_WAIT_V(6); PG8_BAR;
-    } else {
-        PG8_STAGE(PG8_SB(0, 0), cB, voffB); PG8_STAGE(PG8_SA(0, 0), cA, voffA); PG8_STAGE(PG8_SB(0, 1), cB + hstep, voffB); PG8_STAGE(PG8_SA(0, 1), cA + hstep, voffA);
-        if (wr == 1) PG8_BAR;
-        PG8_WAIT_V(4); PG8_BAR;
-        PG8_STAGE(PG8_SB(1, 0), cB + kstepB, voffB); PG8_STAGE(PG8_SA(1, 0), cA + kstepA, voffA); PG8_STAGE(PG8_SB(1, 1), cB + hstep + kstepB, voffB);
-        PG8_WAIT_V(6); PG8_BAR;
-    }
+    PG8_STAGE(PG8_SB(0, 0), cB, voffB); PG8_STAGE(PG8_SB(0, 1), cB + hstep, voffB); PG8_STAGE(PG8_SA(0, 0), cA, voffA); PG8_STAGE(PG8_SA(0, 1), cA + hstep, voffA);
+    if (wr == 1) PG8_BAR;
+    PG8_WAIT_V(2); PG8_BAR;
+    PG8_STAGE(PG8_SB(1, 0), cB + kstepB, voffB); PG8_STAGE(PG8_SA(1, 0), cA + kstepA, voffA); PG8_STAGE(PG8_SB(1, 1), cB + hstep + kstepB, voffB);
+    PG8_WAIT_V(6); PG8_BAR;
     for (;;) {
         const bool has_next = S.next(ui + 1, nxt);
         const char* nA = has_next ? (const char*)g.A + (size_t)nxt.pm * tstep : cA; const char* nB = has_next ? (const char*)g.Bt + (size_t)nxt.pn * tstep : cB;
-        for (int t = 0; t < nt; t += 2) {
-            const bool last = (t == nt - 2);
-            const char* a1 = cA + (size_t)(t + 1) * kstepA;
-            const char* a2 = last ? nA : cA + (size_t)(t + 2) * kstepA; const char* b2 = last ? nB : cB + (size_t)(t + 2) * kstepB;
-            const char* a3 = a2 + kstepA; const char* b3 = b2 + kstepB;
-            if (last && has_next) S.a_ready(nxt);
-            if constexpr (SP2) {
-            PG8_LDB(B0, 0, 0); PG8_LDB(B1, 0, 1); PG8_SCHED; PG8_LDA(At, 0, 0); PG8_STAGE(PG8_SA(1, 1), a1 + hstep, voffA);
-            PG8_WAIT_V(8); PG8_WAIT_L(0); PG8_BAR; PG8_MMA(0, 0, At, B0); PG8_MMA(0, 1, At, B1); PG8_BAR; PG8_SCHED;
-            PG8_LDA(At, 0, 1); PG8_STAGE(PG8_SB(0, 0), b2, voffB); PG8_STAGE(PG8_SB(0, 1), b2 + hstep, voffB); PG8_STAGE(PG8_SA(0, 0), a2, voffA);
-            PG8_WAIT_V(8); PG8_WAIT_L(0); PG8_BAR; PG8_MMA(1, 0, At, B0); PG8_MMA(1, 1, At, B1); PG8_BAR; PG8_SCHED;
-            PG8_LDB(B0, 1, 0); PG8_LDB(B1, 1, 1); PG8_SCHED; PG8_LDA(At, 1, 0); PG8_STAGE(PG8_SA(0, 1), a2 + hstep, voffA);
-            PG8_WAIT_V(8); PG8_WAIT_L(0); PG8_BAR; PG8_MMA(0, 0, At, B0); PG8_MMA(0, 1, At, B1); PG8_BAR; PG8_SCHED;
-            PG8_LDA(At, 1, 1); PG8_STAGE(PG8_SB(1, 0), b3, voffB); PG8_STAGE(PG8_SB(1, 1), b3 + hstep, voffB); PG8_STAGE(PG8_SA(1, 0), a3, voffA);
-            PG8_WAIT_V(8); PG8_WAIT_L(0); PG8_BAR; PG8_MMA(1, 0, At, B0); PG8_MMA(1, 1, At, B1); PG8_BAR; PG8_SCHED;
-            } else {
-            PG8_LDB(B0, 0, 0); PG8_SCHED; PG8_LDA(At, 0, 0); PG8_STAGE(PG8_SA(1, 1), a1 + hstep, voffA);
-            PG8_WAIT_L(8); PG8_BAR; PG8_WAIT_L(0); PG8_MMA(0, 0, At, B0); PG8_BAR; PG8_SCHED;
-            PG8_LDB(B1, 0, 1); PG8_STAGE(PG8_SB(0, 0), b2, voffB);
-            PG8_BAR; PG8_WAIT_L(0); PG8_MMA(0, 1, At, B1); PG8_BAR;
-            PG8_LDA(At, 0, 1); PG8_STAGE(PG8_SA(0, 0), a2, voffA);
-            PG8_BAR; PG8_WAIT_L(0); PG8_MMA(1, 0, At, B0); PG8_BAR; PG8_SCHED;
-            PG8_STAGE(PG8_SB(0, 1), b2 + hstep, voffB);
-            PG8_WAIT_V(6); PG8_BAR; PG8_MMA(1, 1, At, B1); PG8_BAR;
-            PG8_LDB(B0, 1, 0); PG8_SCHED; PG8_LDA(At, 1, 0); PG8_STAGE(PG8_SA(0, 1), a2 + hstep, voffA);
-            PG8_WAIT_L(8); PG8_BAR; PG8_WAIT_L(0); PG8_MMA(0, 0, At, B0); PG8_BAR; PG8_SCHED;
-            PG8_LDB(B1, 1, 1); PG8_STAGE(PG8_SB(1, 0), b3, voffB);
-            PG8_BAR; PG8_WAIT_L(0); PG8_MMA(0, 1, At, B1); PG8_BAR;
-            PG8_LDA(At, 1, 1); PG8_STAGE(PG8_SA(1, 0), a3, voffA);
-            PG8_BAR; PG8_WAIT_L(0); PG8_MMA(1, 0, At, B0); PG8_BAR; PG8_SCHED;
-            PG8_STAGE(PG8_SB(1, 1), b3 + hstep, voffB);
-            PG8_WAIT_V(6); PG8_BAR; PG8_MMA(1, 1, At, B1); PG8_BAR;
-            }
-        }
+#define PG8_ITER(F8) { \
+            const bool last = (t == nt - 2); \
+            const char* a1 = cA + (size_t)(t + 1) * kstepA; \
+            const char* a2 = last ? nA : cA + (size_t)(t + 2) * kstepA; const char* b2 = last ? nB : cB + (size_t)(t + 2) * kstepB; \
+            const char* a3 = a2 + kstepA; const char* b3 = b2 + kstepB; \
+            if (last && has_next) S.a_ready(nxt); \
+            PG8_LDB(B0, 0, 0); PG8_LDB(B1, 0, 1); PG8_SCHED; PG8_LDA(At, 0, 0); PG8_STAGE(PG8_SA(1, 1), a1 + hstep, voffA); \
+            PG8_WAIT_V(8); PG8_WAIT_L(0); PG8_BAR; PG8_MMA(F8, 0, 0, At, B0); PG8_MMA(F8, 0, 1, At, B1); PG8_BAR; PG8_SCHED; \
+            PG8_LDA(At, 0, 1); PG8_STAGE(PG8_SB(0, 0), b2, voffB); PG8_STAGE(PG8_SB(0, 1), b2 + hstep, voffB); PG8_STAGE(PG8_SA(0, 0), a2, voffA); \
+            PG8_WAIT_V(8); PG8_WAIT_L(0); PG8_BAR; PG8_MMA(F8, 1, 0, At, B0); PG8_MMA(F8, 1, 1, At, B1); PG8_BAR; PG8_SCHED; \
+            PG8_LDB(B0, 1, 0); PG8_LDB(B1, 1, 1); PG8_SCHED; PG8_LDA(At, 1, 0); PG8_STAGE(PG8_SA(0, 1), a2 + hstep, voffA); \
+            PG8_WAIT_V(8); PG8_WAIT_L(0); PG8_BAR; PG8_MMA(F8, 0, 0, At, B0); PG8_MMA(F8, 0, 1, At, B1); PG8_BAR; PG8_SCHED; \
+            PG8_LDA(At, 1, 1); PG8_STAGE(PG8_SB(1, 0), b3, voffB); PG8_STAGE(PG8_SB(1, 1), b3 + hstep, voffB); PG8_STAGE(PG8_SA(1, 0), a3, voffA); \
+            PG8_WAIT_V(8); PG8_WAIT_L(0); PG8_BAR; PG8_MMA(F8, 1, 0, At, B0); PG8_MMA(F8, 1, 1, At, B1); PG8_BAR; PG8_SCHED; }
+        int t = 0;
+        if constexpr (NT8 > 0) { const int nt8 = NT8 < nt ? NT8 : nt;
+            _Pragma("nounroll") for (; t < nt8; t += 2) PG8_ITER(true)
+            if constexpr (NT8 < ALL8) asm volatile("s_nop 15\n\ts_nop 15" ::: "memory"); }
+        if constexpr (NT8 < ALL8) {
+            _Pragma("nounroll") for (; t < nt; t += 2) PG8_ITER(false) }
+        if constexpr (NT8 > 0) asm volatile("s_nop 15\n\ts_nop 15\n\ts_nop 15" ::: "memory");
         if constexpr (ALIGN_EPI) { if (wr == 0) PG8_BAR; }
         if constexpr (!Epi::AFTER_DRAIN) { E(acc, cur, wr, wc, fr, fq); S.done(cur); }
         if (!has_next) break;
@@ -310,6 +301,8 @@
 #undef PG8_LDA
 #undef PG8_LDB
 #undef PG8_MMA
+#undef PG8_ITER
+#undef PG8_CAT8
 #undef PG8_WAIT_V
 #undef PG8_WAIT_L
 #undef PG8_BAR
@@ -337,7 +330,9 @@
 constexpr size_t WS_QKVZ = 160 * MiB;
 constexpr size_t WS_ACT = 416 * MiB;
 constexpr size_t WS_XB = 768 * MiB;
-constexpr size_t WS_END = 896 * MiB;
+constexpr size_t WS_XN8 = 896 * MiB;
+constexpr size_t WS_WIN8 = 960 * MiB;
+constexpr size_t WS_END = 962 * MiB;
 static_assert(WS_WGU + (size_t)NGU * D * 2 <= WS_WDN && WS_WDN + (size_t)D * FF * 2 <= WS_XN && WS_ACT + (size_t)M * FF * 2 <= WS_END, "d_ws map");
 constexpr int CW_BAR = 4096;
 constexpr int CW_SS = 65536;
@@ -430,6 +425,7 @@
     float* out;
     bf16_t *Win_t, *Wout_t, *Wgu_t, *Wdn_t;
     bf16_t *XN, *QKVZ, *XB, *ACT;
+    unsigned char *XN8, *Win8;
     float* ss; float* rrow; bf16_t* MIX;
 };
 
@@ -446,6 +442,18 @@
     for (int j = 0; j < 4; ++j) { const int n = (lane >> 3) + 8 * j; const LAS float* s = scr + (8 * c) * 33 + n;
         u32x4 o; o.x = pk2(s[0 * 33], s[1 * 33]); o.y = pk2(s[2 * 33], s[3 * 33]); o.z = pk2(s[4 * 33], s[5 * 33]); o.w = pk2(s[6 * 33], s[7 * 33]);
         *(GAS u32x4*)(WT + tl_off(drow0 + n, k0 + 8 * c, K)) = o; }
+    LDS_WAIT(); asm volatile("" ::: "memory");
+}
+__device__ __forceinline__ unsigned pk4_fp8(float a, float b, float c, float d) {
+    unsigned w = 0; w = (unsigned)__builtin_amdgcn_cvt_pk_fp8_f32(a, b, (int)w, false); w = (unsigned)__builtin_amdgcn_cvt_pk_fp8_f32(c, d, (int)w, true); return w; }
+__device__ __forceinline__ size_t tl8_off(int row, int k, int K) { return (size_t)tl_off(row, k >> 1, K >> 1) * 2 + (k & 1); }
+__device__ __forceinline__ void p0_tile_out8(unsigned char* W8, int K, int drow0, int k0, LAS float* scr, int lane) {
+    LDS_WAIT(); asm volatile("" ::: "memory");
+    const int c = lane & 7;
+#pragma unroll
+    for (int j = 0; j < 4; ++j) { const int n = (lane >> 3) + 8 * j; const LAS float* s = scr + (8 * c) * 33 + n;
+        u32x2 o; o.x = pk4_fp8(32.f * s[0 * 33], 32.f * s[1 * 33], 32.f * s[2 * 33], 32.f * s[3 * 33]); o.y = pk4_fp8(32.f * s[4 * 33], 32.f * s[5 * 33], 32.f * s[6 * 33], 32.f * s[7 * 33]);
+        *(GAS u32x2*)(W8 + tl8_off(drow0 + n, k0 + 8 * c, K)) = o; }
     LDS_WAIT(); asm volatile("" ::: "memory");
 }
 __device__ __forceinline__ void p0_transpose_item(const float* W, int ldw, int K, int k0, int n0, const float* gkv, bf16_t* WT, int drow0, LAS float* scr, int lane) {
@@ -473,7 +481,7 @@
 }
 __device__ __forceinline__ int win_drow(int n0) { const int pn = n0 >> 8, c = n0 & 255; return 256 * pn + 128 * ((c >> 5) & 1) + 32 * (c >> 6); }
 
-template <int R> __device__ __forceinline__ void rms_rows(const float* x, const f32x4 (&gg)[4], bf16_t* XN, float* rrow, int m0, int lane) {
+template <int R> __device__ __forceinline__ void rms_rows(const float* x, const f32x4 (&gg)[4], bf16_t* XN, unsigned char* XN8, float* rrow, int m0, int lane) {
     f32x4 v[R][4]; float s[R];
 #pragma unroll
     for (int r = 0; r < R; ++r) { const GAS f32x4* xr = (const GAS f32x4*)(x + (size_t)(m0 + r) * D) + lane;
@@ -493,10 +501,13 @@
         if (lane == 0) rrow[m0 + r] = ms * rstd;
         bf16_t* orow = XN + tl_off(m0 + r, 4 * lane, D);
 #pragma unroll
-        for (int j = 0; j < 4; ++j) *(GAS unsigned long long*)(orow + (size_t)j * 8 * 512) = (unsigned long long)pk2(v[r][j].x * rstd * gg[j].x, v[r][j].y * rstd * gg[j].y) | ((unsigned long long)pk2(v[r][j].z * rstd * gg[j].z, v[r][j].w * rstd * gg[j].w) << 32); }
-}
-
-struct P0Item { const float* W; const float* gk; bf16_t* WT; int ldw, K, k0, n0, drow0; };
+        for (int j = 0; j < 4; ++j) *(GAS unsigned long long*)(orow + (size_t)j * 8 * 512) = (unsigned long long)pk2(v[r][j].x * rstd * gg[j].x, v[r][j].y * rstd * gg[j].y) | ((unsigned long long)pk2(v[r][j].z * rstd * gg[j].z, v[r][j].w * rstd * gg[j].w) << 32);
+        unsigned char* orow8 = XN8 + tl8_off(m0 + r, 4 * lane, D);
+#pragma unroll
+        for (int j = 0; j < 4; ++j) *(GAS unsigned*)(orow8 + (size_t)j * 4 * 1024) = pk4_fp8(v[r][j].x * rstd * gg[j].x, v[r][j].y * rstd * gg[j].y, v[r][j].z * rstd * gg[j].z, v[r][j].w * rstd * gg[j].w); }
+}
+
+struct P0Item { const float* W; const float* gk; bf16_t* WT; unsigned char* W8; int ldw, K, k0, n0, drow0, ko; };
 __device__ __forceinline__ void p0_prologue(Frame& F) {
     LAS float* scr = (LAS float*)(F.lds + RING_OFF + F.wave * 16384);
     const int gw = F.vcu * NWAVES + F.wave, NGW = F.G * NWAVES, lane = F.lane;
@@ -514,11 +525,12 @@
         const bool has_item = it < NITEMS; P0Item I{};
         if (has_item) {
             int r = it;
-            if (r < I_QKV) { const int nb = r % (3 * NA / 32), kb = r / (3 * NA / 32); I = P0Item{F.w_in, nullptr, F.Win_t, NIN, D, 64 * kb, 32 * nb, win_drow(32 * nb)}; }
-            else if ((r -= I_QKV) < I_O) { const int nb = r % (D / 32), kb = r / (D / 32); I = P0Item{F.w_out, nullptr, F.Wout_t, D, D, 64 * kb, 32 * nb, 32 * nb}; }
+            if (r < I_QKV) { const int nb = r % (3 * NA / 32), kb = r / (3 * NA / 32); I = P0Item{F.w_in, nullptr, nullptr, F.Win8, NIN, D, 64 * kb, 32 * nb, win_drow(32 * nb), 64 * kb}; }
+            else if ((r -= I_QKV) < I_O) { const int nb = r % (D / 32), kb = r / (D / 32); I = kb < 8 ? P0Item{F.w_out, nullptr, nullptr, (unsigned char*)F.Wout_t, D, 2 * KMIX, 64 * kb, 32 * nb, 32 * nb, 64 * kb}
+                                                                                                   : P0Item{F.w_out, nullptr, F.Wout_t, nullptr, D, KMIX, 64 * kb, 32 * nb, 32 * nb, 64 * kb - 256}; }
             else if ((r -= I_O) < 2 * I_G) { const int up = r >= I_G; if (up) r -= I_G; const int nb = r % (FF / 32), kb = r / (FF / 32), n0 = 32 * nb;
-                I = P0Item{up ? F.w_up : F.w_gate, F.g2, F.Wgu_t, FF, D, 64 * kb, n0, 256 * (n0 >> 7) + (n0 & 127) + 128 * up}; }
-            else { r -= 2 * I_G; const int nb = r % (D / 32), kb = r / (D / 32); I = P0Item{F.w_down, nullptr, F.Wdn_t, D, FF, 64 * kb, 32 * nb, 32 * nb}; }
+                I = P0Item{up ? F.w_up : F.w_gate, F.g2, F.Wgu_t, nullptr, FF, D, 64 * kb, n0, 256 * (n0 >> 7) + (n0 & 127) + 128 * up, 64 * kb}; }
+            else { r -= 2 * I_G; const int nb = r % (D / 32), kb = r / (D / 32); I = P0Item{F.w_down, nullptr, F.Wdn_t, nullptr, D, FF, 64 * kb, 32 * nb, 32 * nb, 64 * kb}; }
         }
         float wv[32];
         if (has_item) {
@@ -542,7 +554,7 @@
             }
 #pragma unroll
             for (int i = 0; i < 32; ++i) scr[(2 * i + (lane >> 5)) * 33 + (lane & 31)] = wv[i];
-            p0_tile_out(I.WT, I.K, I.drow0, I.k0, scr, lane);
+            if (I.W8) p0_tile_out8(I.W8, I.K, I.drow0, I.ko, scr, lane); else p0_tile_out(I.WT, I.K, I.drow0, I.ko, scr, lane);
         }
         if (rows_left) {
             float s[8];
@@ -560,11 +572,14 @@
                 if (lane == 0) F.rrow[m0 + r] = ms * rstd;
                 bf16_t* orow = F.XN + tl_off(m0 + r, 4 * lane, D);
 #pragma unroll
-                for (int j = 0; j < 4; ++j) *(GAS unsigned long long*)(orow + (size_t)j * 8 * 512) = (unsigned long long)pk2(v[r][j].x * rstd * gg[j].x, v[r][j].y * rstd * gg[j].y) | ((unsigned long long)pk2(v[r][j].z * rstd * gg[j].z, v[r][j].w * rstd * gg[j].w) << 32); }
+                for (int j = 0; j < 4; ++j) *(GAS unsigned long long*)(orow + (size_t)j * 8 * 512) = (unsigned long long)pk2(v[r][j].x * rstd * gg[j].x, v[r][j].y * rstd * gg[j].y) | ((unsigned long long)pk2(v[r][j].z * rstd * gg[j].z, v[r][j].w * rstd * gg[j].w) << 32);
+                unsigned char* orow8 = F.XN8 + tl8_off(m0 + r, 4 * lane, D);
+#pragma unroll
+                for (int j = 0; j < 4; ++j) *(GAS unsigned*)(orow8 + (size_t)j * 4 * 1024) = pk4_fp8(v[r][j].x * rstd * gg[j].x, v[r][j].y * rstd * gg[j].y, v[r][j].z * rstd * gg[j].z, v[r][j].w * rstd * gg[j].w); }
         }
         it += NGW;
     }
-    if (F.wave == 0) for (int m = rbeg + 8 * nb8; m < rend; ++m) rms_rows<1>(F.x, gg, F.XN, F.rrow, m, lane);
+    if (F.wave == 0) for (int m = rbeg + 8 * nb8; m < rend; ++m) rms_rows<1>(F.x, gg, F.XN, F.XN8, F.rrow, m, lane);
 }
 
 constexpr int AT_IMG = 15 * 40 * 128;
@@ -705,9 +720,10 @@
                         }
                     }
                 }
-                bf16_t* op = MIX + tl_off(u.b * SEQ + r * 64 + cq, u.h * HD + 4 * g, D);
-#pragma unroll
-                for (int n = 0; n < 4; ++n) { u32x2 w; w.x = cvt_pk_bf16(ov[n][0] * il[jb], ov[n][1] * il[jb]); w.y = cvt_pk_bf16(ov[n][2] * il[jb], ov[n][3] * il[jb]); *(u32x2*)(op + (n >> 1) * 512 + (n & 1) * 16) = w; }
+                unsigned char* op = (unsigned char*)MIX + (size_t)tl_off(u.b * SEQ + r * 64 + cq, 32 * u.h, KMIX) * 2 + 4 * g;
+                const float il8 = 8.f * il[jb];
+#pragma unroll
+                for (int n = 0; n < 4; ++n) *(unsigned*)(op + 16 * n) = pk4_fp8(ov[n][0] * il8, ov[n][1] * il8, ov[n][2] * il8, ov[n][3] * il8);
             }
             ATT_WAIT_BAR();
             u = un;
@@ -724,7 +740,7 @@
     const int tb = 32 * gw, b = tb >> 12, t0 = tb & (SEQ - 1);
     const int half = 1 << (lane >> 4);
     const bf16_t* zb = Zg + (size_t)(b * SEQ) * NA + 8 * lane;
-    bf16_t* ob = MIX + tl_off(b * SEQ, NA + 8 * lane, D);
+    bf16_t* ob = MIX + tl_off(b * SEQ, 256 + 8 * lane, KMIX);
     float S[8];
 #pragma unroll
     for (int e = 0; e < 8; ++e) S[e] = 0.f;
@@ -748,7 +764,7 @@
             u32x4 w;
             w.x = cvt_pk_bf16(S[0] * inv - v[0], S[1] * inv - v[1]); w.y = cvt_pk_bf16(S[2] * inv - v[2], S[3] * inv - v[3]);
             w.z = cvt_pk_bf16(S[4] * inv - v[4], S[5] * inv - v[5]); w.w = cvt_pk_bf16(S[6] * inv - v[6], S[7] * inv - v[7]);
-            *(u32x4*)(ob + (size_t)(t >> 4) * (D / 32) * 512 + (t & 15) * 32) = w;
+            *(u32x4*)(ob + (size_t)(t >> 4) * (KMIX / 32) * 512 + (t & 15) * 32) = w;
             const float ma = (t + half < SEQ) ? 1.f : 0.f, ms = (t - half >= 0) ? 1.f : 0.f;
             float a[8], s[8]; up8(za[k], a); up8(zs[k], s);
 #pragma unroll
@@ -777,6 +793,7 @@
     F.x = args.in[0]; F.g1 = args.in[1]; F.w_in = args.in[2]; F.gq = args.in[3]; F.gk = args.in[4]; F.rpb = args.in[5]; F.w_pool = args.in[6];
     F.pscale = args.in[7]; F.w_out = args.in[8]; F.g2 = args.in[9]; F.w_gate = args.in[10]; F.w_up = args.in[11]; F.w_down = args.in[12]; F.out = args.out;
     F.Win_t = (bf16_t*)(ws + WS_WIN); F.Wout_t = (bf16_t*)(ws + WS_WOUT); F.Wgu_t = (bf16_t*)(ws + WS_WGU); F.Wdn_t = (bf16_t*)(ws + WS_WDN);
+    F.XN8 = ws + WS_XN8; F.Win8 = ws + WS_WIN8;
     F.XN = (bf16_t*)(ws + WS_XN); F.QKVZ = (bf16_t*)(ws + WS_QKVZ); F.XB = (bf16_t*)(ws + WS_XB); F.ACT = (bf16_t*)(ws + WS_ACT);
     F.ss = (float*)(ws + WS_CTL) + CW_SS; F.rrow = (float*)(ws + WS_CTL) + CW_SS + M; F.MIX = (bf16_t*)(ws + WS_ACT);
     for (int u = F.tid; u < (LDS_BYTES - LDSCTL_OFF) / 4; u += NWAVES * 64) ((LAS unsigned*)(F.lds + LDSCTL_OFF))[u] = 0u;
@@ -791,21 +808,30 @@
     if (IN(0)) { p0_prologue(F); if (BOTH(0)) GRID_BAR(); }
 
     if (IN(1)) {
-        pg8::Gemm g{F.XN, F.Win_t, M, NIN, D}; pg8::StaticOrder S; S.init(M, NIN, F.G, (int)blockIdx.x);
         { LAS float* gl = (LAS float*)(F.lds + LDS_GAIN_OFF);
           if (F.tid < 64) gl[F.tid] = F.gq[F.tid] * (0.125f * LOG2E); else if (F.tid < 128) gl[F.tid] = F.gk[F.tid - 64];
           __syncthreads(); }
-        pg8::EpiIn E{F.QKVZ, (const LAS float*)(F.lds + LDS_GAIN_OFF)};
-        pg8::gemm_phase<pg8::EpiIn, pg8::StaticOrder, true, PG8_SP2>(F.lds + RING_OFF, g, S, E);
+        {
+            pg8::Gemm g{(const bf16_t*)F.XN8, (const bf16_t*)F.Win8, M, 3 * NA, D / 2, 0x7a7a7a7au, 0x7f7f7f7fu};
+            pg8::StaticOrder S; S.init(M, 3 * NA, F.G, (int)blockIdx.x, 16);
+            pg8::EpiIn E{F.QKVZ, (const LAS float*)(F.lds + LDS_GAIN_OFF), 0};
+            pg8::gemm_phase<pg8::EpiIn, pg8::StaticOrder, true, PG8_SP2, true, pg8::ALL8>(F.lds + RING_OFF, g, S, E);
+        }
+        {
+            pg8::Gemm g{F.XN, F.Win_t + tl_off(3 * NA, 0, D), M, NA, D}; pg8::StaticOrder S; S.init(M, NA, F.G, (int)blockIdx.x);
+            pg8::EpiIn E{F.QKVZ, (const LAS float*)(F.lds + LDS_GAIN_OFF), 6};
+            pg8::gemm_phase<pg8::EpiIn, pg8::StaticOrder, true, PG8_SP2>(F.lds + RING_OFF, g, S, E);
+        }
         if (BOTH(1)) GRID_BAR();
     }
 
     if (IN(2)) { p2_mixer(F); if (BOTH(2)) GRID_BAR(); }
 
     if (IN(3)) {
-        pg8::Gemm g{F.MIX, F.Wout_t, M, D, D}; pg8::StaticOrder S; S.init(M, D, F.G, (int)blockIdx.x);
+        pg8::Gemm g{F.MIX, F.Wout_t, M, D, KMIX, 0x7a7a7a7au, 0x7c7c7c7cu};
+        pg8::StaticOrder S; S.init(M, D, F.G, (int)blockIdx.x);
         pg8::EpiOut E{F.XN, F.rrow, F.g1, F.XB, F.ss};
-        pg8::gemm_phase<pg8::EpiOut, pg8::StaticOrder, true, PG8_SP2>(F.lds + RING_OFF, g, S, E);
+        pg8::gemm_phase<pg8::EpiOut, pg8::StaticOrder, true, PG8_SP2, true, 4>(F.lds + RING_OFF, g, S, E);
         if (BOTH(3)) GRID_BAR();
     }
 
```

New measurement: 1.417 ms. -3.0%, faster.
